# Kernel tuning notes

Measured on AMD Instinct MI355X. Metric: run time of the kernel, lower is better.

The kernel has to match this reference:

```python
"""One inference step (DEPTH layers) of a hybrid chunk-causal streaming encoder.

Each layer (sandwich-normalised single mixer sub-layer, two parallel branches):
  h = RMSNorm_pre(x); ONE combined input projection h @ w_in is split into
    gMLP branch (u, v, SiLU gate z_a), band-attention branch (q, k, v, SiLU gate z_b)
    and two per-channel merge gates (g_a, g_b).
  y_a = gelu(u) * SGU(LN(gelu(v))) * silu(z_a)   128-position chunked spatial gating,
        W_s per channel group masked block-causally at CHUNK=64 granularity.
  y_b = BandAttn(q, k, v) * silu(z_b)             each frame reads its own 64-frame chunk and
        the previous 8 chunks, plus a clipped relative-distance bias per head.
  m   = sigmoid(g_a) * (y_a @ w_up_a) + sigmoid(g_b) * (y_b @ w_up_b)
  x   = x + RMSNorm_post(m @ w_out)
  x   = x + sigmoid(x @ w_ple_gate) * (p[i] @ w_ple_proj)

Inputs: x_prompt (BATCH, SEQ, D_MODEL); x_sample (DEC_BATCH, DEC_SEQ, D_MODEL);
  cache_attn_k / cache_attn_v (DEPTH, DEC_BATCH, min(WINDOW, PAST_LEN), N_HEADS, HEAD_DIM)
    = K/V rows of the newest cached frames (positions PAST_LEN-min(WINDOW,PAST_LEN)..PAST_LEN-1);
  p_prompt (DEPTH, BATCH, SEQ, PLE_DIM); p_sample (DEPTH, DEC_BATCH, DEC_SEQ, PLE_DIM); weights.
Returns (y_prompt, y_sample, new_k_prompt, new_v_prompt, new_k_sample, new_v_sample,
         gmlp_v_prompt, gmlp_v_sample):
  y_prompt (BATCH, SEQ, D_MODEL); y_sample (DEC_BATCH, DEC_SEQ, D_MODEL);
  new_k_prompt / new_v_prompt (DEPTH, BATCH, min(WINDOW, SEQ), N_HEADS, HEAD_DIM): newest rows the band can still read;
  new_k_sample / new_v_sample (DEPTH, DEC_BATCH, DEC_SEQ, N_HEADS, HEAD_DIM): rows appended this step;
  gmlp_v_prompt (DEPTH, BATCH, GMLP_CHUNK, D_BRANCH): normalised v rows of the last 128-chunk;
  gmlp_v_sample (DEPTH, DEC_BATCH, DEC_SEQ, D_BRANCH): normalised v rows opening the new 128-chunk.
"""
import jax, jax.numpy as jnp
from jax import lax
import numpy as np

D_MODEL = 4096
BATCH = 8
SEQ = 2048
DEPTH = 1
DEC_BATCH = 32
DEC_SEQ = 16
PAST_LEN = 1024

CHUNK = 64
D_BRANCH = D_MODEL // 2
GMLP_CHUNK = 128
GMLP_GROUPS = 8
GMLP_GDIM = D_BRANCH // GMLP_GROUPS
N_HEADS = 16
HEAD_DIM = D_BRANCH // N_HEADS
PAST_CHUNKS = 8
BAND = (PAST_CHUNKS + 1) * CHUNK
WINDOW = PAST_CHUNKS * CHUNK
REL_CLIP = 128
PLE_DIM = 256
EPS = 1e-6
NEG_INF = -1e30


def _rmsnorm(x, g):
    xf = x.astype(jnp.float32)
    y = xf * lax.rsqrt(jnp.mean(xf * xf, axis=-1, keepdims=True) + EPS)
    return (y * g.astype(jnp.float32)).astype(x.dtype)


def _layernorm(x, g, b):
    xf = x.astype(jnp.float32)
    xc = xf - jnp.mean(xf, axis=-1, keepdims=True)
    y = xc * lax.rsqrt(jnp.mean(xc * xc, axis=-1, keepdims=True) + EPS)
    return (y * g.astype(jnp.float32) + b.astype(jnp.float32)).astype(x.dtype)


def _chunk_causal_mask(n):
    c = jnp.arange(n) // CHUNK
    return c[None, :] <= c[:, None]


def _rel_bias(rel_bias, d):
    idx = jnp.clip(d, -REL_CLIP, REL_CLIP) + REL_CLIP
    return jnp.take(rel_bias.astype(jnp.float32), idx, axis=1)


def _project_in(x, pre_g, w_in):
    h = _rmsnorm(x, pre_g)
    sizes = [D_BRANCH] * 7 + [D_MODEL] * 2
    offs = [int(o) for o in np.cumsum(sizes)[:-1]]
    return jnp.split(h @ w_in, offs, axis=-1)


def _gmlp_uv(u, v, ln_g, ln_b):
    u = jax.nn.gelu(u, approximate=False)
    vn = _layernorm(jax.nn.gelu(v, approximate=False), ln_g, ln_b)
    return u, vn


def _sgu_prompt(vn, w_s, b_s):
    B, S, _ = vn.shape
    n = S // GMLP_CHUNK
    w = jnp.where(_chunk_causal_mask(GMLP_CHUNK)[None], w_s, 0)
    vg = vn.reshape(B, n, GMLP_CHUNK, GMLP_GROUPS, GMLP_GDIM)
    out = jnp.einsum('gij,bnjgc->bnigc', w, vg) + b_s.T[None, None, :, :, None]
    return out.reshape(B, S, D_BRANCH)


def _sgu_sample(vn, w_s, b_s):
    B, T, _ = vn.shape
    w = jnp.where(_chunk_causal_mask(T)[None], w_s[:, :T, :T], 0)
    vg = vn.reshape(B, T, GMLP_GROUPS, GMLP_GDIM)
    out = jnp.einsum('gij,bjgc->bigc', w, vg) + b_s[:, :T].T[None, :, :, None]
    return out.reshape(B, T, D_BRANCH)


def _band_attention_prompt(q, k, v, rel_bias):
    B, S, H, Dh = q.shape
    n_c = S // CHUNK
    qc = (q * (Dh ** -0.5)).reshape(B, n_c, CHUNK, H, Dh)
    pad = ((0, 0), (WINDOW, 0), (0, 0), (0, 0))
    kc = jnp.pad(k, pad).reshape(B, n_c + PAST_CHUNKS, CHUNK, H, Dh)
    vc = jnp.pad(v, pad).reshape(B, n_c + PAST_CHUNKS, CHUNK, H, Dh)
    scores = jnp.concatenate(
        [jnp.einsum('bcqhd,bckhd->bhcqk', qc, kc[:, s:s + n_c]) for s in range(PAST_CHUNKS + 1)],
        axis=-1).astype(jnp.float32)
    q_off = jnp.arange(CHUNK)
    k_off = jnp.arange(BAND) - WINDOW
    bias = _rel_bias(rel_bias, q_off[:, None] - k_off[None, :])
    valid = (jnp.arange(n_c)[:, None] + (jnp.arange(BAND) // CHUNK)[None, :] - PAST_CHUNKS) >= 0
    scores = jnp.where(valid[None, None, :, None, :], scores + bias[None, :, None], NEG_INF)
    probs = jax.nn.softmax(scores, axis=-1).astype(v.dtype)
    out = jnp.einsum('bhcqk,bckhd->bcqhd', probs[..., :CHUNK], vc[:, 0:n_c])
    for s in range(1, PAST_CHUNKS + 1):
        out = out + jnp.einsum('bhcqk,bckhd->bcqhd',
                               probs[..., s * CHUNK:(s + 1) * CHUNK], vc[:, s:s + n_c])
    return out.reshape(B, S, H, Dh)


def _band_attention_sample(q, k_new, v_new, k_cache, v_cache, rel_bias):
    Dh = q.shape[-1]
    T = q.shape[1]
    Lc = k_cache.shape[1]
    keys = jnp.concatenate([k_cache, k_new], axis=1)
    vals = jnp.concatenate([v_cache, v_new], axis=1)
    scores = jnp.einsum('bqhd,bkhd->bhqk', q * (Dh ** -0.5), keys).astype(jnp.float32)
    k_off = jnp.concatenate([jnp.arange(Lc) - Lc, jnp.arange(T)])
    bias = _rel_bias(rel_bias, jnp.arange(T)[:, None] - k_off[None, :])
    probs = jax.nn.softmax(scores + bias[None], axis=-1).astype(vals.dtype)
    return jnp.einsum('bhqk,bkhd->bqhd', probs, vals)


def _merge_and_residual(x, y_a, y_b, g_a, g_b, w_up_a, w_up_b, w_out, post_g):
    m = jax.nn.sigmoid(g_a) * (y_a @ w_up_a) + jax.nn.sigmoid(g_b) * (y_b @ w_up_b)
    return x + _rmsnorm(m @ w_out, post_g)


def _ple(x, p, w_pg, w_pp):
    return x + jax.nn.sigmoid(x @ w_pg) * (p @ w_pp)


def _prompt_layer(x, p, pre_g, post_g, w_in, ln_g, ln_b, w_s, b_s, rel_bias,
                  w_up_a, w_up_b, w_out, w_pg, w_pp):
    B, S, _ = x.shape
    u, v, z_a, q, k, val, z_b, g_a, g_b = _project_in(x, pre_g, w_in)
    u, vn = _gmlp_uv(u, v, ln_g, ln_b)
    y_a = u * _sgu_prompt(vn, w_s, b_s) * jax.nn.silu(z_a)
    qh = q.reshape(B, S, N_HEADS, HEAD_DIM)
    kh = k.reshape(B, S, N_HEADS, HEAD_DIM)
    vh = val.reshape(B, S, N_HEADS, HEAD_DIM)
    y_b = _band_attention_prompt(qh, kh, vh, rel_bias).reshape(B, S, D_BRANCH) * jax.nn.silu(z_b)
    x = _merge_and_residual(x, y_a, y_b, g_a, g_b, w_up_a, w_up_b, w_out, post_g)
    x = _ple(x, p, w_pg, w_pp)
    keep = min(WINDOW, S)
    return x, kh[:, S - keep:], vh[:, S - keep:], vn[:, S - GMLP_CHUNK:]


def _sample_layer(x, p, k_cache, v_cache, pre_g, post_g, w_in, ln_g, ln_b, w_s, b_s, rel_bias,
                  w_up_a, w_up_b, w_out, w_pg, w_pp):
    B, T, _ = x.shape
    u, v, z_a, q, k, val, z_b, g_a, g_b = _project_in(x, pre_g, w_in)
    u, vn = _gmlp_uv(u, v, ln_g, ln_b)
    y_a = u * _sgu_sample(vn, w_s, b_s) * jax.nn.silu(z_a)
    qh = q.reshape(B, T, N_HEADS, HEAD_DIM)
    kh = k.reshape(B, T, N_HEADS, HEAD_DIM)
    vh = val.reshape(B, T, N_HEADS, HEAD_DIM)
    y_b = _band_attention_sample(qh, kh, vh, k_cache, v_cache, rel_bias).reshape(B, T, D_BRANCH)
    y_b = y_b * jax.nn.silu(z_b)
    x = _merge_and_residual(x, y_a, y_b, g_a, g_b, w_up_a, w_up_b, w_out, post_g)
    x = _ple(x, p, w_pg, w_pp)
    return x, kh, vh, vn


def setup_inputs(seed: int = 0) -> dict:
    key = jax.random.key(seed)
    ks = jax.random.split(key, 20)

    def nrm(k, shape, scale):
        return jax.random.normal(k, shape, jnp.float32) * scale

    cache_len = min(WINDOW, PAST_LEN)
    d_in = 7 * D_BRANCH + 2 * D_MODEL
    return {
        'x_prompt': nrm(ks[0], (BATCH, SEQ, D_MODEL), 1.0),
        'x_sample': nrm(ks[1], (DEC_BATCH, DEC_SEQ, D_MODEL), 1.0),
        'cache_attn_k': nrm(ks[2], (DEPTH, DEC_BATCH, cache_len, N_HEADS, HEAD_DIM), 1.0),
        'cache_attn_v': nrm(ks[3], (DEPTH, DEC_BATCH, cache_len, N_HEADS, HEAD_DIM), 1.0),
        'p_prompt': nrm(ks[4], (DEPTH, BATCH, SEQ, PLE_DIM), 1.0),
        'p_sample': nrm(ks[5], (DEPTH, DEC_BATCH, DEC_SEQ, PLE_DIM), 1.0),
        'norm_pre_g': 1.0 + nrm(ks[6], (DEPTH, D_MODEL), 0.01),
        'norm_post_g': 1.0 + nrm(ks[7], (DEPTH, D_MODEL), 0.01),
        'w_in': nrm(ks[8], (DEPTH, D_MODEL, d_in), D_MODEL ** -0.5),
        'gmlp_ln_g': 1.0 + nrm(ks[9], (DEPTH, D_BRANCH), 0.01),
        'gmlp_ln_b': nrm(ks[10], (DEPTH, D_BRANCH), 0.01),
        'gmlp_w_s': nrm(ks[11], (DEPTH, GMLP_GROUPS, GMLP_CHUNK, GMLP_CHUNK), 0.5 * GMLP_CHUNK ** -0.5),
        'gmlp_b_s': 1.0 + nrm(ks[12], (DEPTH, GMLP_GROUPS, GMLP_CHUNK), 0.01),
        'attn_rel_bias': nrm(ks[13], (DEPTH, N_HEADS, 2 * REL_CLIP + 1), 0.1),
        'w_up_a': nrm(ks[14], (DEPTH, D_BRANCH, D_MODEL), D_BRANCH ** -0.5),
        'w_up_b': nrm(ks[15], (DEPTH, D_BRANCH, D_MODEL), D_BRANCH ** -0.5),
        'w_out': nrm(ks[16], (DEPTH, D_MODEL, D_MODEL), D_MODEL ** -0.5),
        'w_ple_gate': nrm(ks[17], (DEPTH, D_MODEL, D_MODEL), D_MODEL ** -0.5),
        'w_ple_proj': nrm(ks[18], (DEPTH, PLE_DIM, D_MODEL), PLE_DIM ** -0.5),
    }


def reference(x_prompt, x_sample, cache_attn_k, cache_attn_v, p_prompt, p_sample,
              norm_pre_g, norm_post_g, w_in, gmlp_ln_g, gmlp_ln_b, gmlp_w_s, gmlp_b_s,
              attn_rel_bias, w_up_a, w_up_b, w_out, w_ple_gate, w_ple_proj):
    xp = x_prompt
    xs = x_sample
    kp_l, vp_l, ks_l, vs_l, gp_l, gs_l = [], [], [], [], [], []
    for i in range(DEPTH):
        xp, kp, vp, gp = _prompt_layer(
            xp, p_prompt[i], norm_pre_g[i], norm_post_g[i], w_in[i], gmlp_ln_g[i], gmlp_ln_b[i],
            gmlp_w_s[i], gmlp_b_s[i], attn_rel_bias[i], w_up_a[i], w_up_b[i], w_out[i],
            w_ple_gate[i], w_ple_proj[i])
        xs, kn, vn, gn = _sample_layer(
            xs, p_sample[i], cache_attn_k[i], cache_attn_v[i], norm_pre_g[i], norm_post_g[i],
            w_in[i], gmlp_ln_g[i], gmlp_ln_b[i], gmlp_w_s[i], gmlp_b_s[i], attn_rel_bias[i],
            w_up_a[i], w_up_b[i], w_out[i], w_ple_gate[i], w_ple_proj[i])
        kp_l.append(kp)
        vp_l.append(vp)
        ks_l.append(kn)
        vs_l.append(vn)
        gp_l.append(gp)
        gs_l.append(gn)
    new_k_prompt = jnp.stack(kp_l)
    new_v_prompt = jnp.stack(vp_l)
    new_k_sample = jnp.stack(ks_l)
    new_v_sample = jnp.stack(vs_l)
    gmlp_v_prompt = jnp.stack(gp_l)
    gmlp_v_sample = jnp.stack(gs_l)
    return (xp, xs, new_k_prompt, new_v_prompt, new_k_sample, new_v_sample, gmlp_v_prompt, gmlp_v_sample)
```

## Files before the change

### kernel.hip

```cpp
#include <hip/hip_runtime.h>
#include <cstdio>
#include <cstdint>

#ifndef MK_N_LAUNCHES
#define MK_N_LAUNCHES 1
#endif

constexpr int DM = 4096, DBR = 2048, NB = 8, SEQ = 2048, DECB = 32, DECT = 16;
constexpr int MP = NB * SEQ, MS = DECB * DECT, M = MP + MS;
constexpr int NIN = 7 * DBR + 2 * DM;
constexpr int NH = 16, HD = 128, PLE = 256, NGRP = 8, GCH = 128, GDIM = 256, CACHE = 512, NREL = 257;
constexpr float EPS = 1e-6f;
constexpr size_t OFF_Y = 0, OFF_KP = (size_t)M * DM, OFF_VP = OFF_KP + (size_t)NB * 512 * DBR, OFF_KS = OFF_VP + (size_t)NB * 512 * DBR,
                 OFF_VS = OFF_KS + (size_t)MS * DBR, OFF_GP = OFF_VS + (size_t)MS * DBR, OFF_GS = OFF_GP + (size_t)NB * GCH * DBR, OUT_TOTAL = OFF_GS + (size_t)MS * DBR;
constexpr size_t MiB = 1u << 20;
constexpr size_t WS_CTL = 0, CTL_ZERO_BYTES = 1 * MiB;
constexpr size_t WS_WIN = 1 * MiB, WS_WUA = 177 * MiB, WS_WUB = 193 * MiB, WS_WOUT = 209 * MiB, WS_WPG = 241 * MiB, WS_WPP = 273 * MiB, WS_WS = 275 * MiB, WS_PB = 276 * MiB;
constexpr size_t WS_H = 285 * MiB;
constexpr size_t WS_SEG = 417 * MiB;
constexpr size_t SEG2K = (size_t)M * DBR * 2;
constexpr size_t WS_P = 1143 * MiB, WS_SLAB = 1275 * MiB, WS_END = 1339 * MiB;
constexpr size_t WS_MBUF = WS_SEG, WS_T = WS_SEG + 2 * SEG2K, WS_X1B = WS_SEG + 4 * SEG2K;
static_assert(SEG2K == 66 * MiB && WS_SEG + 7 * SEG2K + 4 * SEG2K == WS_P && WS_H + 2 * SEG2K == WS_SEG, "ws map");
constexpr int CW_TMO = 0, CW_BAR = 4096;

#define GAS __attribute__((address_space(1)))
#define LAS __attribute__((address_space(3)))
typedef unsigned short bf16;
typedef unsigned v4u __attribute__((ext_vector_type(4)));
typedef unsigned v2u __attribute__((ext_vector_type(2)));
typedef float f32x4 __attribute__((ext_vector_type(4)));
typedef float f32x2 __attribute__((ext_vector_type(2)));
typedef float f32x16 __attribute__((ext_vector_type(16)));
typedef short bf16x8 __attribute__((ext_vector_type(8)));
typedef short s16x4 __attribute__((ext_vector_type(4)));
typedef GAS unsigned gu32;
#define RLX_AGENT __ATOMIC_RELAXED, __HIP_MEMORY_SCOPE_AGENT
#define LDS_WAIT() asm volatile("s_waitcnt lgkmcnt(0)" ::: "memory")
#define VM_WAIT() asm volatile("s_waitcnt vmcnt(0)" ::: "memory")

typedef __bf16 bf16x2_t __attribute__((ext_vector_type(2)));
__device__ __forceinline__ unsigned cvt_pk_bf16(float lo, float hi) { const f32x2 v = {lo, hi}; return __builtin_bit_cast(unsigned, __builtin_convertvector(v, bf16x2_t)); }
__device__ __forceinline__ float bf_lo(unsigned w) { return __uint_as_float(w << 16); }
__device__ __forceinline__ float bf_hi(unsigned w) { return __uint_as_float(w & 0xffff0000u); }
__device__ __forceinline__ float bf2f(bf16 b) { return __uint_as_float(((unsigned)b) << 16); }
__device__ __forceinline__ float sigmoid_f(float v) { return __builtin_amdgcn_rcpf(1.0f + __builtin_amdgcn_exp2f(-1.4426950408889634f * v)); }
__device__ __forceinline__ float silu_f(float v) { return v * sigmoid_f(v); }
__device__ __forceinline__ f32x2 gelu_pk(f32x2 v) {
    const f32x2 av = __builtin_elementwise_abs(v), d = av * 0.2316418882f + 1.0f;
    f32x2 t; t.x = __builtin_amdgcn_rcpf(d.x); t.y = __builtin_amdgcn_rcpf(d.y);
    f32x2 q = t * 0.5307027145f + (-0.7265760135f); q = q * t + 0.7107068705f; q = q * t + (-0.142248368f); q = q * t + 0.127414796f; q = q * t;
    const f32x2 s = (v * v) * (-0.72134752044f);
    f32x2 e; e.x = __builtin_amdgcn_exp2f(s.x); e.y = __builtin_amdgcn_exp2f(s.y);
    const f32x2 m = v * (q * e), r = v - m;
    f32x2 o; o.x = v.x < 0.f ? m.x : r.x; o.y = v.y < 0.f ? m.y : r.y; return o;
}
__device__ __forceinline__ float wave_sum(float v) {
#pragma unroll
    for (int o = 1; o < 64; o <<= 1) v += __shfl_xor(v, o);
    return v;
}

namespace pg8 {
#define PG8_LAS __attribute__((address_space(3)))
typedef unsigned short bf16_t;
constexpr int BM = 256, BK = 64, HALF = 128, HTB = HALF * BK * 2, STAGE_BYTES = 8 * HTB, NXCD = 8, WGM = 8;
__host__ __device__ __forceinline__ int lds_byte(int r, int c) { const int st = (r >> 4) * 2 + (c >> 5), rr = r & 15, cc = c & 31, ob = rr * 64 + cc * 2; return st * 1024 + (ob ^ (((ob >> 9) & 1) << 5)); }
__host__ __device__ __forceinline__ void stage_rc(int b, int& R, int& C) { const int st = b / 1024, sb = b % 1024, swz = sb ^ (((sb >> 9) & 1) << 5); R = (st >> 1) * 16 + swz / 64; C = (st & 1) * 32 + (swz % 64) / 2; }
__host__ __device__ __forceinline__ int perm32(int rho) { const int n = rho >> 4, i = rho & 15; return 8 * (i >> 2) + 4 * n + (i & 3); }

struct Unit { int pm, pn, seg, kind, ks, nt; const char* a; const char* b; };
struct Order {
    const bf16_t *A, *Bt, *A2, *Bt2; int lda, ldb;
    int nMf, nN, nfull, G, c, nseg, ntf, nsub, nslice, nts, pm_sub0, nf_c, sub_first = 0, w0 = 0;
    __device__ void init(const bf16_t* A_, const bf16_t* Bt_, const bf16_t* A2_, const bf16_t* Bt2_, int lda_, int ldb_, int Mfull, int N_, int Kseg, int nseg_, int G_, int c_, int Msub, int nslice_, int pm_sub0_) {
        A = A_; Bt = Bt_; A2 = A2_; Bt2 = Bt2_; lda = lda_; ldb = ldb_; nMf = Mfull / BM; nN = N_ / BM; nfull = nMf * nN; G = G_; c = c_; nseg = nseg_; ntf = Kseg / BK;
        nslice = nslice_; nsub = (Msub / BM) * nN * nslice_; nts = nslice_ ? (Kseg * nseg_ / nslice_) / BK : 0; pm_sub0 = pm_sub0_;
        nf_c = (c < nfull) ? (nfull - c + G - 1) / G : 0;
    }
    __device__ void set_range(int w0_, int w1_) { w0 = w0_; const int cnt = w1_ - w0_; nf_c = (c >= 0 && c < cnt) ? (cnt - c + G - 1) / G : 0; }
    __device__ bool next(int i_, Unit& u) const {
        int i = i_; const size_t tA = (size_t)BM * lda * 2, tB = (size_t)BM * ldb * 2;
        const int ns_c = (c < nsub) ? (nsub - c + G - 1) / G : 0;
        if (sub_first) { if (i_ < ns_c) i = nf_c * nseg + i_; else { i = i_ - ns_c; if (i >= nf_c * nseg) return false; } }
        if (i < nf_c * nseg) {
            const int r = (nseg == 2) ? (i >> 1) : i; u.seg = (nseg == 2) ? (i & 1) : 0; u.kind = 0; u.ks = 0; u.nt = ntf;
            int wgid = w0 + r * G + c; { const int q = nfull / NXCD, rr = nfull % NXCD, xcd = wgid % NXCD, off = wgid / NXCD; wgid = (xcd < rr ? xcd * (q + 1) : rr * (q + 1) + (xcd - rr) * q) + off; }
            const int nig = WGM * nN, gid = wgid / nig, fm = gid * WGM, gsz = (nMf - fm) < WGM ? (nMf - fm) : WGM;
            u.pm = fm + ((wgid % nig) % gsz); u.pn = (wgid % nig) / gsz;
            u.a = (const char*)(u.seg ? A2 : A) + (size_t)u.pm * tA; u.b = (const char*)(u.seg ? Bt2 : Bt) + (size_t)u.pn * tB; return true;
        }
        const long sidx = (long)(nf_c + (i - nf_c * nseg)) * G + c - nfull;
        if (sidx < 0 || sidx >= nsub) return false;
        const int s = (int)sidx, ks = s % nslice, tile = s / nslice, sps = nslice / nseg;
        u.kind = 1; u.ks = ks; u.nt = nts; u.pn = tile % nN; u.pm = pm_sub0 + tile / nN; u.seg = ks / sps;
        const size_t kofs = (size_t)(ks % sps) * nts * BK * 2;
        u.a = (const char*)(u.seg ? A2 : A) + (size_t)u.pm * tA + kofs; u.b = (const char*)(u.seg ? Bt2 : Bt) + (size_t)u.pn * tB + kofs; return true;
    }
};

template <class Epi, bool ALIGN_EPI = true>
__device__ __forceinline__ void gemm_phase(PG8_LAS unsigned char* lds, const Order& S, const Epi& E) {
    const int tid = threadIdx.x, wid = __builtin_amdgcn_readfirstlane(tid >> 6), lane = tid & 63, wr = wid >> 2, wc = wid & 3, fr = lane & 15, fq = lane >> 4;
    unsigned voffA[2], voffB[2];
#pragma unroll
    for (int i = 0; i < 2; ++i) { int R, C; stage_rc(tid * 16 + i * 8192, R, C); const int Rb = Epi::PERM ? ((R & ~31) + perm32(R & 31)) : R;
        voffA[i] = (unsigned)(R * S.lda + C) * 2u; voffB[i] = (unsigned)(Rb * S.ldb + C) * 2u; }
    const size_t kstep = (size_t)(BK * 2);
    const size_t hstepA = (size_t)HALF * S.lda * 2, hstepB = (size_t)HALF * S.ldb * 2;
    const unsigned ldsw = (unsigned)wid * 1024u;
    const int aoff = lds_byte(wr * 64 + fr, fq * 8), boff = lds_byte(wc * 32 + fr, fq * 8);
#define PG8_SA(b, h) (((b) * 2 + (h)) * HTB)
#define PG8_SB(b, h) ((4 + (b) * 2 + (h)) * HTB)
#define PG8_STAGE(bufoff, gbase, voff) do { _Pragma("unroll") for (int _i = 0; _i < 2; ++_i) \
        __builtin_amdgcn_global_load_lds((const unsigned*)((const char*)(gbase) + (voff)[_i]), (PG8_LAS unsigned*)(lds + (bufoff) + ldsw + _i * 8192), 16, 0, 0); } while (0)
#define PG8_LDA(dst, b, h) do { _Pragma("unroll") for (int m = 0; m < 4; ++m) _Pragma("unroll") for (int k = 0; k < 2; ++k) dst[m][k] = *(const PG8_LAS bf16x8*)(lds + PG8_SA(b, h) + aoff + m * 2048 + k * 1024); } while (0)
#define PG8_LDB(dst, b, h) do { _Pragma("unroll") for (int n = 0; n < 2; ++n) _Pragma("unroll") for (int k = 0; k < 2; ++k) dst[n][k] = *(const PG8_LAS bf16x8*)(lds + PG8_SB(b, h) + boff + n * 2048 + k * 1024); } while (0)
#define PG8_MMA(ai, bj, At, Bt) do { __builtin_amdgcn_sched_barrier(0); __builtin_amdgcn_s_setprio(1); _Pragma("unroll") for (int m = 0; m < 4; ++m) _Pragma("unroll") for (int n = 0; n < 2; ++n) _Pragma("unroll") for (int k = 0; k < 2; ++k) \
        acc[ai][bj][m][n] = __builtin_amdgcn_mfma_f32_16x16x32_bf16(Bt[n][k], At[m][k], acc[ai][bj][m][n], 0, 0, 0); __builtin_amdgcn_s_setprio(0); __builtin_amdgcn_sched_barrier(0); } while (0)
#define PG8_WAIT_V(n) asm volatile("s_waitcnt vmcnt(" #n ")" ::: "memory")
#define PG8_WAIT_L(n) asm volatile("s_waitcnt lgkmcnt(" #n ")" ::: "memory")
#define PG8_BAR __builtin_amdgcn_s_barrier()
#define PG8_SCHED __builtin_amdgcn_sched_barrier(0)
    Unit cur, nxt; int ui = 0;
    if (!S.next(0, cur)) return;
    f32x4 acc[2][2][4][2];
#pragma unroll
    for (int a = 0; a < 2; ++a)
#pragma unroll
        for (int b = 0; b < 2; ++b)
#pragma unroll
            for (int m = 0; m < 4; ++m)
#pragma unroll
                for (int n = 0; n < 2; ++n) acc[a][b][m][n] = (f32x4){0.f, 0.f, 0.f, 0.f};
    bf16x8 At[4][2], B0[2][2], B1[2][2];
    const char* cA = cur.a; const char* cB = cur.b;
    PG8_STAGE(PG8_SB(0, 0), cB, voffB); PG8_STAGE(PG8_SB(0, 1), cB + hstepB, voffB); PG8_STAGE(PG8_SA(0, 0), cA, voffA); PG8_STAGE(PG8_SA(0, 1), cA + hstepA, voffA);
    if (wr == 1) PG8_BAR;
    PG8_WAIT_V(2); PG8_BAR;
    PG8_STAGE(PG8_SB(1, 0), cB + kstep, voffB); PG8_STAGE(PG8_SA(1, 0), cA + kstep, voffA); PG8_STAGE(PG8_SB(1, 1), cB + hstepB + kstep, voffB);
    PG8_WAIT_V(6); PG8_BAR;
    for (;;) {
        const bool has_next = S.next(ui + 1, nxt);
        const char* nA = has_next ? nxt.a : cA; const char* nB = has_next ? nxt.b : cB;
        const int nt = cur.nt;
        for (int t = 0; t < nt; t += 2) {
            const bool last = (t == nt - 2);
            const char* a1 = cA + (size_t)(t + 1) * kstep;
            const char* a2 = last ? nA : cA + (size_t)(t + 2) * kstep; const char* b2 = last ? nB : cB + (size_t)(t + 2) * kstep;
            const char* a3 = a2 + kstep; const char* b3 = b2 + kstep;
            PG8_LDB(B0, 0, 0); PG8_LDB(B1, 0, 1); PG8_SCHED; PG8_LDA(At, 0, 0); PG8_STAGE(PG8_SA(1, 1), a1 + hstepA, voffA);
            PG8_WAIT_V(8); PG8_WAIT_L(0); PG8_BAR; PG8_MMA(0, 0, At, B0); PG8_MMA(0, 1, At, B1); PG8_BAR; PG8_SCHED;
            PG8_LDA(At, 0, 1); PG8_STAGE(PG8_SB(0, 0), b2, voffB); PG8_STAGE(PG8_SB(0, 1), b2 + hstepB, voffB); PG8_STAGE(PG8_SA(0, 0), a2, voffA);
            PG8_WAIT_V(8); PG8_WAIT_L(0); PG8_BAR; PG8_MMA(1, 0, At, B0); PG8_MMA(1, 1, At, B1); PG8_BAR; PG8_SCHED;
            PG8_LDB(B0, 1, 0); PG8_LDB(B1, 1, 1); PG8_SCHED; PG8_LDA(At, 1, 0); PG8_STAGE(PG8_SA(0, 1), a2 + hstepA, voffA);
            PG8_WAIT_V(8); PG8_WAIT_L(0); PG8_BAR; PG8_MMA(0, 0, At, B0); PG8_MMA(0, 1, At, B1); PG8_BAR; PG8_SCHED;
            PG8_LDA(At, 1, 1); PG8_STAGE(PG8_SB(1, 0), b3, voffB); PG8_STAGE(PG8_SB(1, 1), b3 + hstepB, voffB); PG8_STAGE(PG8_SA(1, 0), a3, voffA);
            PG8_WAIT_V(8); PG8_WAIT_L(0); PG8_BAR; PG8_MMA(1, 0, At, B0); PG8_MMA(1, 1, At, B1); PG8_BAR; PG8_SCHED;
        }
        if (ALIGN_EPI) { if (wr == 0) PG8_BAR; }
        E(acc, cur, wr, wc, fr, fq);
        if (!has_next) break;
        if (!(Epi::TWOSEG && nxt.seg == 1)) {
#pragma unroll
        for (int a = 0; a < 2; ++a)
#pragma unroll
            for (int b = 0; b < 2; ++b)
#pragma unroll
                for (int m = 0; m < 4; ++m)
#pragma unroll
                    for (int n = 0; n < 2; ++n) acc[a][b][m][n] = (f32x4){0.f, 0.f, 0.f, 0.f};
        }
        cur = nxt; cA = nA; cB = nB; ++ui;
        if (ALIGN_EPI) { if (wr == 1) PG8_BAR; }
    }
    PG8_WAIT_V(0);
    if (!ALIGN_EPI) { if (wr == 0) PG8_BAR; }
    PG8_BAR;
#undef PG8_SA
#undef PG8_SB
#undef PG8_STAGE
#undef PG8_LDA
#undef PG8_LDB
#undef PG8_MMA
#undef PG8_WAIT_V
#undef PG8_WAIT_L
#undef PG8_BAR
#undef PG8_SCHED
}

template <bool PERM_>
__device__ __forceinline__ void slab_store(const f32x4 (&acc)[2][2][4][2], const Unit& u, int wr, int wc, int fr, int fq, bf16_t* slab, int pm_sub0, const bf16_t* Gt, const bf16_t* Gt2 = nullptr) {
    const int rloc = (u.pm - pm_sub0) * BM + wr * 64 + fr, grow = u.pm * BM + wr * 64 + fr;
    bf16_t* sb = slab + (size_t)u.ks * (512 * DM);
#pragma unroll
    for (int ai = 0; ai < 2; ++ai)
#pragma unroll
        for (int m = 0; m < 4; ++m) {
#pragma unroll
            for (int bj = 0; bj < 2; ++bj) {
                if (PERM_) { const int col = u.pn * BM + bj * HALF + wc * 32 + 8 * fq; f32x4 v0 = acc[ai][bj][m][0], v1 = acc[ai][bj][m][1];
                    if (Gt) { const v4u b = *(const v4u*)(Gt + (size_t)(grow + ai * HALF + m * 16) * DM + col); v0 *= (f32x4){bf_lo(b.x), bf_hi(b.x), bf_lo(b.y), bf_hi(b.y)}; v1 *= (f32x4){bf_lo(b.z), bf_hi(b.z), bf_lo(b.w), bf_hi(b.w)}; }
                    if (Gt2) { const v4u b = *(const v4u*)(Gt2 + (size_t)(grow + ai * HALF + m * 16) * DM + col); v0 *= (f32x4){bf_lo(b.x), bf_hi(b.x), bf_lo(b.y), bf_hi(b.y)}; v1 *= (f32x4){bf_lo(b.z), bf_hi(b.z), bf_lo(b.w), bf_hi(b.w)}; }
                    v4u w; w.x = cvt_pk_bf16(v0[0], v0[1]); w.y = cvt_pk_bf16(v0[2], v0[3]); w.z = cvt_pk_bf16(v1[0], v1[1]); w.w = cvt_pk_bf16(v1[2], v1[3]);
                    *(v4u*)(sb + (size_t)(rloc + ai * HALF + m * 16) * DM + col) = w; }
                else {
#pragma unroll
                    for (int n = 0; n < 2; ++n) { const int col = u.pn * BM + bj * HALF + wc * 32 + 16 * n + 4 * fq; const f32x4 v = acc[ai][bj][m][n];
                        v2u w; w.x = cvt_pk_bf16(v[0], v[1]); w.y = cvt_pk_bf16(v[2], v[3]); *(v2u*)(sb + (size_t)(rloc + ai * HALF + m * 16) * DM + col) = w; } }
            }
            asm volatile("" ::: "memory"); }
}
struct EpiStore {
    static constexpr bool PERM = true, TWOSEG = false;
    bf16_t* O; int ldc; bf16_t* slab; int pm_sub0;
    __device__ __forceinline__ void operator()(f32x4 (&acc)[2][2][4][2], const Unit& u, int wr, int wc, int fr, int fq) const {
        if (u.kind == 1) { slab_store<true>(acc, u, wr, wc, fr, fq, slab, pm_sub0, nullptr); return; }
        const int row0 = u.pm * BM + wr * 64 + fr, col0 = u.pn * BM + wc * 32 + 8 * fq;
#pragma unroll
        for (int ai = 0; ai < 2; ++ai)
#pragma unroll
            for (int m = 0; m < 4; ++m) { bf16_t* rowp = O + (size_t)(row0 + ai * HALF + m * 16) * ldc + col0;
#pragma unroll
                for (int bj = 0; bj < 2; ++bj) { const f32x4 v0 = acc[ai][bj][m][0], v1 = acc[ai][bj][m][1];
                    v4u w; w.x = cvt_pk_bf16(v0[0], v0[1]); w.y = cvt_pk_bf16(v0[2], v0[3]); w.z = cvt_pk_bf16(v1[0], v1[1]); w.w = cvt_pk_bf16(v1[2], v1[3]);
                    *(v4u*)(rowp + bj * HALF) = w; } }
    }
};
struct EpiIn {
    static constexpr bool PERM = true, TWOSEG = false;
    bf16_t* seg0; float* out; int pmo;
    template <int ACT, bool F32OUT>
    __device__ __forceinline__ void run(const f32x4 (&acc)[2][2][4][2], bf16_t* O, int ldc, int row0, int col0, float* fo) const {
#pragma unroll
        for (int ai = 0; ai < 2; ++ai)
#pragma unroll
            for (int m = 0; m < 4; ++m) { bf16_t* rowp = O + (size_t)(row0 + ai * HALF + m * 16) * ldc + col0;
#pragma unroll
                for (int bj = 0; bj < 2; ++bj) { f32x4 v0 = acc[ai][bj][m][0], v1 = acc[ai][bj][m][1];
                    if (F32OUT) { float* fp = fo + (size_t)(ai * HALF + m * 16) * DBR + bj * HALF; *(f32x4*)fp = v0; *(f32x4*)(fp + 4) = v1; }
                    if (ACT == 1) { f32x2 a = gelu_pk((f32x2){v0[0], v0[1]}), b = gelu_pk((f32x2){v0[2], v0[3]}), c = gelu_pk((f32x2){v1[0], v1[1]}), d = gelu_pk((f32x2){v1[2], v1[3]});
                        v0 = (f32x4){a.x, a.y, b.x, b.y}; v1 = (f32x4){c.x, c.y, d.x, d.y}; }
                    if (ACT == 2) {
#pragma unroll
                        for (int j = 0; j < 4; ++j) { v0[j] = silu_f(v0[j]); v1[j] = silu_f(v1[j]); } }
                    if (ACT == 3) {
#pragma unroll
                        for (int j = 0; j < 4; ++j) { v0[j] = sigmoid_f(v0[j]); v1[j] = sigmoid_f(v1[j]); } }
                    v4u w; w.x = cvt_pk_bf16(v0[0], v0[1]); w.y = cvt_pk_bf16(v0[2], v0[3]); w.z = cvt_pk_bf16(v1[0], v1[1]); w.w = cvt_pk_bf16(v1[2], v1[3]);
                    *(v4u*)(rowp + bj * HALF) = w; } }
    }
    template <int KIND  >
    __device__ __forceinline__ void run_pair(const f32x4 (&acc)[2][2][4][2], bf16_t* O1, bf16_t* O2, int ldc, int row0, int ch0) const {
#pragma unroll
        for (int ai = 0; ai < 2; ++ai)
#pragma unroll
            for (int m = 0; m < 4; ++m) { const size_t ro = (size_t)(row0 + ai * HALF + m * 16) * ldc + ch0;
#pragma unroll
                for (int bj = 0; bj < 2; ++bj) { const f32x4 v0 = acc[ai][bj][m][0], v1 = acc[ai][bj][m][1];
                    if (KIND == 0) { const f32x2 a = gelu_pk((f32x2){v0[0], v0[1]}), b = gelu_pk((f32x2){v0[2], v0[3]});
                        v2u w; w.x = cvt_pk_bf16(a.x * silu_f(v1[0]), a.y * silu_f(v1[1])); w.y = cvt_pk_bf16(b.x * silu_f(v1[2]), b.y * silu_f(v1[3]));
                        *(v2u*)(O1 + ro + bj * (HALF / 2)) = w; }
                    else { float r[4], sb[4];
#pragma unroll
                        for (int j = 0; j < 4; ++j) { const float ea = __builtin_amdgcn_exp2f(-1.4426950408889634f * v0[j]), eb = __builtin_amdgcn_exp2f(-1.4426950408889634f * v1[j]);
                            sb[j] = __builtin_amdgcn_rcpf(1.0f + eb); r[j] = (1.0f + eb) * __builtin_amdgcn_rcpf(1.0f + ea); }
                        v2u w1, w2; w1.x = cvt_pk_bf16(r[0], r[1]); w1.y = cvt_pk_bf16(r[2], r[3]); w2.x = cvt_pk_bf16(sb[0], sb[1]); w2.y = cvt_pk_bf16(sb[2], sb[3]);
                        *(v2u*)(O1 + ro + bj * (HALF / 2)) = w1; *(v2u*)(O2 + ro + bj * (HALF / 2)) = w2; } } }
    }
    __device__ __forceinline__ void operator()(f32x4 (&acc)[2][2][4][2], const Unit& u, int wr, int wc, int fr, int fq) const {
        const int pn = u.pn, pm = u.pm + pmo, rloc = wr * 64 + fr, row0 = pm * BM + rloc;
        if (pn >= 56) { const int ch0 = (pn - 56) * HALF + wc * 16 + 4 * fq;
            run_pair<1>(acc, seg0 + (size_t)7 * M * DBR, seg0 + (size_t)7 * M * DBR + (size_t)M * DM, DM, row0, ch0); return; }
        if (pn < 16) { run_pair<0>(acc, seg0, nullptr, DBR, row0, pn * HALF + wc * 16 + 4 * fq); return; }
        if (pn < 24) { run<1, false>(acc, seg0 + (size_t)M * DBR, DBR, row0, (pn - 16) * BM + wc * 32 + 8 * fq, nullptr); return; }
        const int s = pn >> 3, col0 = (pn & 7) * BM + wc * 32 + 8 * fq; bf16_t* O = seg0 + (size_t)s * M * DBR;
        if (s == 6) { run<2, false>(acc, O, DBR, row0, col0, nullptr); return; }
        if (s == 3) { run<0, false>(acc, O, DBR, row0, col0, nullptr); return; }
        float* fo = nullptr;
        if (pm >= 64) fo = out + (s == 4 ? OFF_KS : OFF_VS) + (size_t)((pm - 64) * BM + rloc) * DBR + col0;
        else if ((pm & 7) >= 6) fo = out + (s == 4 ? OFF_KP : OFF_VP) + (size_t)((pm >> 3) * 512 + ((pm & 7) - 6) * BM + rloc) * DBR + col0;
        if (fo) run<0, true>(acc, O, DBR, row0, col0, fo); else run<0, false>(acc, O, DBR, row0, col0, nullptr);
    }
};
struct EpiMerge {
    static constexpr bool PERM = true, TWOSEG = true;
    const bf16_t* SGA; const bf16_t* SGB; bf16_t* O;
    __device__ __forceinline__ void operator()(f32x4 (&acc)[2][2][4][2], const Unit& u, int wr, int wc, int fr, int fq) const {
        const int row0 = u.pm * BM + wr * 64 + fr, col0 = u.pn * BM + wc * 32 + 8 * fq;
#define MG_OFF(it) ((size_t)(row0 + ((it) >> 2) * HALF + ((it) & 3) * 16) * DM + col0)
        if (u.seg == 0) {
            v4u ga[2][2];
            { const size_t off = MG_OFF(0); ga[0][0] = *(const v4u*)(SGA + off); ga[0][1] = *(const v4u*)(SGA + off + HALF); }
#pragma unroll
            for (int it = 0; it < 8; ++it) { const int ai = it >> 2, m = it & 3, cb = it & 1, nb = cb ^ 1;
                if (it + 1 < 8) { const size_t off = MG_OFF(it + 1); ga[nb][0] = *(const v4u*)(SGA + off); ga[nb][1] = *(const v4u*)(SGA + off + HALF); }
                asm volatile("" ::: "memory");
#pragma unroll
                for (int bj = 0; bj < 2; ++bj) { const v4u a = ga[cb][bj];
                    acc[ai][bj][m][0] *= (f32x4){bf_lo(a.x), bf_hi(a.x), bf_lo(a.y), bf_hi(a.y)}; acc[ai][bj][m][1] *= (f32x4){bf_lo(a.z), bf_hi(a.z), bf_lo(a.w), bf_hi(a.w)}; }
                asm volatile("" ::: "memory"); }
        } else {
            v4u gb[2][2];
            { const size_t off = MG_OFF(0); gb[0][0] = *(const v4u*)(SGB + off); gb[0][1] = *(const v4u*)(SGB + off + HALF); }
#pragma unroll
            for (int it = 0; it < 8; ++it) { const int ai = it >> 2, m = it & 3, cb = it & 1, nb = cb ^ 1;
                if (it + 1 < 8) { const size_t off = MG_OFF(it + 1); gb[nb][0] = *(const v4u*)(SGB + off); gb[nb][1] = *(const v4u*)(SGB + off + HALF); }
                asm volatile("" ::: "memory");
                const size_t off = MG_OFF(it);
#pragma unroll
                for (int bj = 0; bj < 2; ++bj) { const v4u b = gb[cb][bj];
                    const f32x4 v0 = acc[ai][bj][m][0] * (f32x4){bf_lo(b.x), bf_hi(b.x), bf_lo(b.y), bf_hi(b.y)}, v1 = acc[ai][bj][m][1] * (f32x4){bf_lo(b.z), bf_hi(b.z), bf_lo(b.w), bf_hi(b.w)};
                    v4u w; w.x = cvt_pk_bf16(v0[0], v0[1]); w.y = cvt_pk_bf16(v0[2], v0[3]); w.z = cvt_pk_bf16(v1[0], v1[1]); w.w = cvt_pk_bf16(v1[2], v1[3]);
                    *(v4u*)(O + off + bj * HALF) = w; }
                asm volatile("" ::: "memory"); }
        }
#undef MG_OFF
    }
};
struct EpiMergeSub {
    static constexpr bool PERM = true, TWOSEG = false;
    const bf16_t* SGA; const bf16_t* SGB; bf16_t* slab; int pm_sub0;
    __device__ __forceinline__ void operator()(f32x4 (&acc)[2][2][4][2], const Unit& u, int wr, int wc, int fr, int fq) const {
        slab_store<true>(acc, u, wr, wc, fr, fq, slab, pm_sub0, SGB, u.seg ? nullptr : SGA);
    }
};
struct EpiFinal {
    static constexpr bool PERM = false, TWOSEG = false;
    float* Y; const bf16_t* P; bf16_t* slab; int pm_sub0; const bf16_t* XB;
    __device__ __forceinline__ void operator()(f32x4 (&acc)[2][2][4][2], const Unit& u, int wr, int wc, int fr, int fq) const {
        if (u.kind == 1) { slab_store<false>(acc, u, wr, wc, fr, fq, slab, pm_sub0, nullptr); return; }
        const int row0 = u.pm * BM + wr * 64 + fr, col0 = u.pn * BM + wc * 32 + 4 * fq;
#define FN_OFF(it) ((size_t)(row0 + ((it) >> 2) * HALF + ((it) & 3) * 16) * DM + col0)
        v2u xv[2][4], pv[2][4];
        { const size_t off = FN_OFF(0);
#pragma unroll
          for (int q = 0; q < 4; ++q) { const size_t o2 = off + (q >> 1) * HALF + (q & 1) * 16; xv[0][q] = *(const v2u*)(XB + o2); pv[0][q] = *(const v2u*)(P + o2); } }
#pragma unroll
        for (int it = 0; it < 8; ++it) { const int ai = it >> 2, m = it & 3, cb = it & 1, nb = cb ^ 1;
            if (it + 1 < 8) { const size_t off = FN_OFF(it + 1);
#pragma unroll
                for (int q = 0; q < 4; ++q) { const size_t o2 = off + (q >> 1) * HALF + (q & 1) * 16; xv[nb][q] = *(const v2u*)(XB + o2); pv[nb][q] = *(const v2u*)(P + o2); } }
            asm volatile("" ::: "memory");
            const size_t off = FN_OFF(it);
#pragma unroll
            for (int q = 0; q < 4; ++q) { const int bj = q >> 1, n = q & 1; const size_t o2 = off + bj * HALF + n * 16; const v2u x1 = xv[cb][q], p = pv[cb][q]; const f32x4 a = acc[ai][bj][m][n];
                f32x4 y; y[0] = bf_lo(x1.x) + sigmoid_f(a[0]) * bf_lo(p.x); y[1] = bf_hi(x1.x) + sigmoid_f(a[1]) * bf_hi(p.x); y[2] = bf_lo(x1.y) + sigmoid_f(a[2]) * bf_lo(p.y); y[3] = bf_hi(x1.y) + sigmoid_f(a[3]) * bf_hi(p.y);
                *(f32x4*)(Y + o2) = y; }
            asm volatile("" ::: "memory"); }
#undef FN_OFF
    }
};
}

namespace att {
constexpr float SCALE = 0.08838834764831845f, THR = 8.f;
constexpr int SHM = 16384;
constexpr int OFF_V = 0, OFF_K = 2 * SHM, OFF_TAB = 4 * SHM, OFF_WS = 4 * SHM + 2048, LDS_NEED = OFF_WS + 8 * 256;
#define KSWZ(row, colB) ((row) * 256 + ((colB) ^ (((row) & 7) << 4)))
#define SBAR() __builtin_amdgcn_sched_barrier(0)
__device__ __forceinline__ int v_st(int k, int c) { const int kk = (k & ~0xC) | ((k & 4) << 1) | ((k & 8) >> 1); return ((kk >> 3) * 4 + (c >> 5)) * 512 + ((kk & 7) * 32 + (c & 31)) * 2; }
__device__ __forceinline__ int v_rd_base(int lane) { return ((lane & 3) << 3) | (((lane >> 2) & 3) << 6) | (((lane >> 4) & 1) << 5) | (((lane >> 5) & 1) << 8); }
constexpr int v_rd_off(int d0, int ks, int half) { return d0 * 512 + ks * 4096 + half * 2048; }
__device__ __forceinline__ int crow(int r, int hi) { return (r & 3) + 8 * (r >> 2) + 4 * hi; }
__device__ __forceinline__ void partialSM(f32x16& p0, f32x16& p1, float& m_reg, float& mn, float& alpha) {
    float pmax = p0[0];
#pragma unroll
    for (int r = 1; r < 16; ++r) pmax = fmaxf(pmax, p0[r]);
#pragma unroll
    for (int r = 0; r < 16; ++r) pmax = fmaxf(pmax, p1[r]);
    { auto rr = __builtin_amdgcn_permlane32_swap(__float_as_uint(pmax), __float_as_uint(pmax), false, false);
      pmax = fmaxf(__uint_as_float(rr[0]), __uint_as_float(rr[1])); }
    constexpr float C2 = 1.4426950408889634f * SCALE;
    if (__builtin_expect(__all((pmax - m_reg) * SCALE <= THR), 1)) { mn = m_reg; alpha = 1.f; }
    else { mn = fmaxf(m_reg, pmax); alpha = __builtin_amdgcn_exp2f((m_reg - mn) * C2); m_reg = mn; }
    const float mnL = -mn * C2;
#pragma unroll
    for (int r = 0; r < 16; ++r) p0[r] = fmaf(p0[r], C2, mnL);
#pragma unroll
    for (int r = 0; r < 16; ++r) p1[r] = fmaf(p1[r], C2, mnL);
#pragma unroll
    for (int r = 0; r < 16; ++r) p0[r] = __builtin_amdgcn_exp2f(p0[r]);
}
__device__ __forceinline__ void finishSM(f32x16& p0, f32x16& p1, float alpha, float& l_reg, bf16x8& pa0, bf16x8& pa1, bf16x8& pa2, bf16x8& pa3) {
#pragma unroll
    for (int r = 0; r < 16; ++r) p1[r] = __builtin_amdgcn_exp2f(p1[r]);
    float ps = 0;
#pragma unroll
    for (int r = 0; r < 16; ++r) ps += p0[r];
#pragma unroll
    for (int r = 0; r < 16; ++r) ps += p1[r];
    { auto rr = __builtin_amdgcn_permlane32_swap(__float_as_uint(ps), __float_as_uint(ps), false, false);
      ps = __uint_as_float(rr[0]) + __uint_as_float(rr[1]); }
    l_reg = l_reg * alpha + ps;
#define PK4(P, B_, OUT) do { unsigned a0 = cvt_pk_bf16(P[B_+0], P[B_+1]), a1 = cvt_pk_bf16(P[B_+2], P[B_+3]);                          \
        unsigned b0 = cvt_pk_bf16(P[B_+4], P[B_+5]), b1 = cvt_pk_bf16(P[B_+6], P[B_+7]);                                             \
        auto r0 = __builtin_amdgcn_permlane32_swap(a0, b0, false, false); auto r1 = __builtin_amdgcn_permlane32_swap(a1, b1, false, false); \
        v4u w = {r0[0], r1[0], r0[1], r1[1]}; OUT = *reinterpret_cast<bf16x8*>(&w); } while (0)
    PK4(p0, 0, pa0); PK4(p0, 8, pa1); PK4(p1, 0, pa2); PK4(p1, 8, pa3);
#undef PK4
}
template <int KB>
__device__ __forceinline__ void qkt(f32x16& p0, f32x16& p1, const char* K_lds, int r32, int hi, const bf16x8* qr) {
    const char* kb[4];
#pragma unroll
    for (int dd = 0; dd < 4; ++dd) kb[dd] = K_lds + KB * SHM + KSWZ(r32, (dd * 16 + hi * 8) * 2);
#pragma unroll
    for (int hf = 0; hf < 2; ++hf) {
        bf16x8 f0[4], f1[4];
#pragma unroll
        for (int dd = 0; dd < 4; ++dd) { const char* a = kb[dd] + hf * 128; f0[dd] = *reinterpret_cast<const bf16x8*>(a); f1[dd] = *reinterpret_cast<const bf16x8*>(a + 32 * 256); }
        asm volatile("s_waitcnt lgkmcnt(0)" ::: "memory"); SBAR();
#pragma unroll
        for (int dd = 0; dd < 4; ++dd) { p0 = __builtin_amdgcn_mfma_f32_32x32x16_bf16(f0[dd], qr[hf * 4 + dd], p0, 0, 0, 0); p1 = __builtin_amdgcn_mfma_f32_32x32x16_bf16(f1[dd], qr[hf * 4 + dd], p1, 0, 0, 0); }
    }
}
template <int VB>
__device__ __forceinline__ void pv_tile(f32x16* o, int vb0, bf16x8 pa0, bf16x8 pa1, bf16x8 pa2, bf16x8 pa3) {
#define TRRD(dst, off) asm volatile("ds_read_b64_tr_b16 %0, %1 offset:%2" : "=&v"(dst) : "v"(vb0), "i"(off) : "memory")
#define PV_KS(ks, PA) do { s16x4 l0, l1, l2, l3, h0, h1, h2, h3; constexpr int b_ = VB * SHM + v_rd_off(0, ks, 0); \
        TRRD(l0, b_); TRRD(h0, b_ + 2048); TRRD(l1, b_ + 512); TRRD(h1, b_ + 512 + 2048); TRRD(l2, b_ + 1024); TRRD(h2, b_ + 1024 + 2048); TRRD(l3, b_ + 1536); TRRD(h3, b_ + 1536 + 2048); \
        asm volatile("s_waitcnt lgkmcnt(0)" ::: "memory"); SBAR();   \
        o[0] = __builtin_amdgcn_mfma_f32_32x32x16_bf16(PA, (bf16x8){l0[0], l0[1], l0[2], l0[3], h0[0], h0[1], h0[2], h0[3]}, o[0], 0, 0, 0);   \
        o[1] = __builtin_amdgcn_mfma_f32_32x32x16_bf16(PA, (bf16x8){l1[0], l1[1], l1[2], l1[3], h1[0], h1[1], h1[2], h1[3]}, o[1], 0, 0, 0);   \
        o[2] = __builtin_amdgcn_mfma_f32_32x32x16_bf16(PA, (bf16x8){l2[0], l2[1], l2[2], l2[3], h2[0], h2[1], h2[2], h2[3]}, o[2], 0, 0, 0);   \
        o[3] = __builtin_amdgcn_mfma_f32_32x32x16_bf16(PA, (bf16x8){l3[0], l3[1], l3[2], l3[3], h3[0], h3[1], h3[2], h3[3]}, o[3], 0, 0, 0); } while (0)
    PV_KS(0, pa0); PV_KS(1, pa1); PV_KS(2, pa2); PV_KS(3, pa3);
#undef PV_KS
#undef TRRD
}

__device__ __forceinline__ void prompt_units(char* lds, const bf16* Q, const bf16* Kt, const bf16* Vt, const bf16* SZB, bf16* YB, const float* rel, int it0, int stride, int nit) {
    const int tid = threadIdx.x, wid = __builtin_amdgcn_readfirstlane(tid >> 6), lane = tid & 63, r32 = lane & 31, hi = lane >> 5;
    char* V_lds = lds + OFF_V; char* K_lds = lds + OFF_K; float* tab = (float*)(lds + OFF_TAB);
    float* wsx = (float*)(lds + OFF_WS) + wid * 64; float* li_l = wsx, * al_l = wsx + 32;
    const int sr = tid >> 4, sc = (tid & 15) * 8, vst0 = v_st(sr, sc), vst1 = v_st(32 + sr, sc), kws = KSWZ(sr, sc * 2);
    const int vb0 = (int)(uintptr_t)V_lds + v_rd_base(lane);
    const int qo = 32 * (wid & 1) + r32;
    if (it0 >= nit) return;
    bf16x8 qr[8], st_k0, st_k1, st_v0, st_v1;
#define JLO(qb_) ((4 * (qb_) - 8) > 0 ? (4 * (qb_) - 8) : 0)
#define QLOAD(b_, h_, qb_) do { const bf16* qp_ = Q + (size_t)((b_) * SEQ + (qb_) * 256 + wid * 32 + r32) * DBR + (h_) * HD; \
        _Pragma("unroll") for (int d0 = 0; d0 < 8; ++d0) qr[d0] = *reinterpret_cast<const bf16x8*>(qp_ + d0 * 16 + hi * 8); } while (0)
#define SLOAD(Kp, Vp, k0) do { st_v0 = *reinterpret_cast<const bf16x8*>((Vp) + (size_t)((k0) + sr) * DBR); st_v1 = *reinterpret_cast<const bf16x8*>((Vp) + (size_t)((k0) + 32 + sr) * DBR); \
                               st_k0 = *reinterpret_cast<const bf16x8*>((Kp) + (size_t)((k0) + sr) * DBR); st_k1 = *reinterpret_cast<const bf16x8*>((Kp) + (size_t)((k0) + 32 + sr) * DBR); } while (0)
#define SWRITE(bf) do { *(bf16x8*)(V_lds + (bf) * SHM + vst0) = st_v0; *(bf16x8*)(V_lds + (bf) * SHM + vst1) = st_v1; \
                        *(bf16x8*)(K_lds + (bf) * SHM + kws) = st_k0; *(bf16x8*)(K_lds + (bf) * SHM + kws + 32 * 256) = st_k1; } while (0)
    int it = it0, hprev = -1;
    { const int qb = it >> 7, bh = it & 127, b = bh >> 4, h = bh & 15;
      QLOAD(b, h, qb); SLOAD(Kt + (size_t)(b * SEQ) * DBR + h * HD + sc, Vt + (size_t)(b * SEQ) * DBR + h * HD + sc, JLO(qb) * 64);
      if (tid < NREL) tab[tid] = rel[h * NREL + tid] * (1.0f / SCALE); hprev = h;
      SWRITE(0); __syncthreads(); }
    for (;;) {
        const int qb = it >> 7, bh = it & 127, b = bh >> 4, h = bh & 15;
        const int rowbase = b * SEQ + qb * 256;
        const int j_lo = JLO(qb), NT = 4 * qb + 4 - j_lo;
        const int cw = 4 * qb + (wid >> 1);
        const bf16* Kh = Kt + (size_t)(b * SEQ) * DBR + h * HD + sc; const bf16* Vh = Vt + (size_t)(b * SEQ) * DBR + h * HD + sc;
        float m_reg = -1e30f, l_reg = 0.f; f32x16 o[4] = {};
        const float tab256 = tab[256];
#define STEP(t, BUF) do { \
        if ((t) + 1 < NT) SLOAD(Kh, Vh, (j_lo + (t) + 1) * 64); \
        const int cd = cw - (j_lo + (t)); \
        if (cd >= 0 && cd <= 8) { \
            f32x16 p0, p1; \
            if (cd >= 3) { _Pragma("unroll") for (int r = 0; r < 16; ++r) { p0[r] = tab256; p1[r] = tab256; } } \
            else { const int dq = 64 * cd + qo - 4 * hi + 128; \
                _Pragma("unroll") for (int r = 0; r < 16; ++r) { const int c = (r & 3) + 8 * (r >> 2); int i0 = dq - c, i1 = dq - c - 32; i0 = i0 > 256 ? 256 : i0; i1 = i1 > 256 ? 256 : i1; p0[r] = tab[i0]; p1[r] = tab[i1]; } } \
            SBAR(); qkt<BUF>(p0, p1, K_lds, r32, hi, qr); \
            float mn, al; partialSM(p0, p1, m_reg, mn, al); \
            if (__any(al < 1.f)) { if (hi == 0) al_l[r32] = al; LDS_WAIT(); \
                _Pragma("unroll") for (int d_ = 0; d_ < 4; ++d_) _Pragma("unroll") for (int r = 0; r < 16; ++r) o[d_][r] *= al_l[crow(r, hi)]; } \
            bf16x8 pa0, pa1, pa2, pa3; finishSM(p0, p1, al, l_reg, pa0, pa1, pa2, pa3); SBAR(); \
            pv_tile<BUF>(o, vb0, pa0, pa1, pa2, pa3); \
        } \
        if ((t) + 1 < NT) SWRITE((BUF) ^ 1); \
        __syncthreads(); } while (0)
        for (int t = 0; t < NT; t += 2) { STEP(t, 0); STEP(t + 1, 1); }
#undef STEP
        const int itn = it + stride; const bool more = itn < nit;
        if (more) { const int qbn = itn >> 7, bhn = itn & 127, bn = bhn >> 4, hn = bhn & 15;
            QLOAD(bn, hn, qbn); SLOAD(Kt + (size_t)(bn * SEQ) * DBR + hn * HD + sc, Vt + (size_t)(bn * SEQ) * DBR + hn * HD + sc, JLO(qbn) * 64); }
        if (hi == 0) li_l[r32] = l_reg; LDS_WAIT();
        float rli[16];
#pragma unroll
        for (int r = 0; r < 16; ++r) rli[r] = __builtin_amdgcn_rcpf(li_l[crow(r, hi)]);
        const int odd = r32 & 1;
        unsigned zp[16][2];
#pragma unroll
        for (int r = 0; r < 16; ++r) { const size_t go = (size_t)(rowbase + wid * 32 + crow(r, hi)) * DBR + h * HD + (r32 - odd) + odd * 32;
#pragma unroll
            for (int p = 0; p < 2; ++p) zp[r][p] = *(const unsigned*)(SZB + go + p * 64); }
#pragma unroll
        for (int r = 0; r < 16; ++r) { const size_t go = (size_t)(rowbase + wid * 32 + crow(r, hi)) * DBR + h * HD + (r32 - odd) + odd * 32;
#pragma unroll
            for (int p = 0; p < 2; ++p) { const float va = o[2 * p][r] * rli[r], vb = o[2 * p + 1][r] * rli[r];
                const float keep = odd ? vb : va, recv = __shfl_xor(odd ? va : vb, 1);
                const float lo = odd ? recv : keep, hi_ = odd ? keep : recv;
                *(unsigned*)(YB + go + p * 64) = cvt_pk_bf16(lo * bf_lo(zp[r][p]), hi_ * bf_hi(zp[r][p])); } }
        __syncthreads();
        if (!more) break;
        { const int hn = (itn & 127) & 15; if (hn != hprev) { if (tid < NREL) tab[tid] = rel[hn * NREL + tid] * (1.0f / SCALE); hprev = hn; } }
        SWRITE(0);
        __syncthreads();
        it = itn;
    }
#undef JLO
#undef QLOAD
#undef SLOAD
#undef SWRITE
}

constexpr int S_OFF_P = 0, S_OFF_ML = 8 * 80 * 16 * 4, S_OFF_OW = S_OFF_ML + 8 * 32 * 4 + 0, S_LDS_NEED = S_OFF_OW + 8 * 16 * 128 * 4;
__device__ __forceinline__ void sample_unit(char* lds, const bf16* Q, const bf16* Kt, const bf16* Vt, const bf16* SZB, bf16* YB, const float* ck, const float* cv, const float* rel, int b, int h) {
    const int tid = threadIdx.x, wid = __builtin_amdgcn_readfirstlane(tid >> 6), lane = tid & 63, l15 = lane & 15, kq = lane >> 4;
    float* Pw = (float*)(lds + S_OFF_P) + wid * 80 * 16; float* ML = (float*)(lds + S_OFF_ML); float* OW = (float*)(lds + S_OFF_OW);
    const int rowbase = MP + b * DECT;
    constexpr float L2E = 1.4426950408889634f;
    bf16x8 qf[4];
#pragma unroll
    for (int ks = 0; ks < 4; ++ks) qf[ks] = *reinterpret_cast<const bf16x8*>(Q + (size_t)(rowbase + l15) * DBR + h * HD + ks * 32 + kq * 8);
    const float* relh = rel + h * NREL;
    const int nblk = (wid == 0) ? 5 : 4;
    float sc[5][4];
#pragma unroll
    for (int kb = 0; kb < 5; ++kb) { if (kb < nblk) {
        f32x4 acc = {0.f, 0.f, 0.f, 0.f};
        if (kb < 4) { const float* kp = ck + ((size_t)(b * CACHE + wid * 64 + kb * 16 + l15) * NH + h) * HD + kq * 8;
#pragma unroll
            for (int ks = 0; ks < 4; ++ks) { const f32x4 x0 = *(const f32x4*)(kp + ks * 32), x1 = *(const f32x4*)(kp + ks * 32 + 4);
                v4u w = {cvt_pk_bf16(x0[0], x0[1]), cvt_pk_bf16(x0[2], x0[3]), cvt_pk_bf16(x1[0], x1[1]), cvt_pk_bf16(x1[2], x1[3])};
                acc = __builtin_amdgcn_mfma_f32_16x16x32_bf16(*reinterpret_cast<bf16x8*>(&w), qf[ks], acc, 0, 0, 0); } }
        else { const bf16* kp = Kt + (size_t)(rowbase + l15) * DBR + h * HD + kq * 8;
#pragma unroll
            for (int ks = 0; ks < 4; ++ks) acc = __builtin_amdgcn_mfma_f32_16x16x32_bf16(*reinterpret_cast<const bf16x8*>(kp + ks * 32), qf[ks], acc, 0, 0, 0); }
#pragma unroll
        for (int i = 0; i < 4; ++i) { int d;
            if (kb < 4) d = l15 + CACHE - (wid * 64 + kb * 16 + 4 * kq + i); else d = l15 - (4 * kq + i);
            d = d > 128 ? 128 : d; sc[kb][i] = (acc[i] * SCALE + relh[d + 128]) * L2E; }
    } else {
#pragma unroll
        for (int i = 0; i < 4; ++i) sc[kb][i] = -1e30f; } }
    float mx = -1e30f;
#pragma unroll
    for (int kb = 0; kb < 5; ++kb)
#pragma unroll
        for (int i = 0; i < 4; ++i) mx = fmaxf(mx, sc[kb][i]);
    mx = fmaxf(mx, __shfl_xor(mx, 16)); mx = fmaxf(mx, __shfl_xor(mx, 32));
    float ls = 0.f;
#pragma unroll
    for (int kb = 0; kb < 5; ++kb)
#pragma unroll
        for (int i = 0; i < 4; ++i) { const float p = (kb < nblk) ? __builtin_amdgcn_exp2f(sc[kb][i] - mx) : 0.f; ls += p; if (kb < nblk) Pw[(kb * 16 + 4 * kq + i) * 16 + l15] = p; }
    ls += __shfl_xor(ls, 16); ls += __shfl_xor(ls, 32);
    if (kq == 0) { ML[wid * 32 + l15] = mx; ML[wid * 32 + 16 + l15] = ls; }
    LDS_WAIT();
    f32x2 ov[16];
#pragma unroll
    for (int q = 0; q < 16; ++q) ov[q] = (f32x2){0.f, 0.f};
    const float* vp = cv + ((size_t)(b * CACHE + wid * 64) * NH + h) * HD + 2 * lane;
#pragma unroll 4
    for (int k = 0; k < 64; ++k) { const f32x2 v = *(const f32x2*)(vp + (size_t)k * NH * HD); const f32x4* pr = (const f32x4*)(Pw + k * 16);
#pragma unroll
        for (int q4 = 0; q4 < 4; ++q4) { const f32x4 p = pr[q4];
            ov[4 * q4 + 0] += v * p[0]; ov[4 * q4 + 1] += v * p[1]; ov[4 * q4 + 2] += v * p[2]; ov[4 * q4 + 3] += v * p[3]; } }
    if (wid == 0) {
        for (int k = 0; k < 16; ++k) { const unsigned vw = *(const unsigned*)(Vt + (size_t)(rowbase + k) * DBR + h * HD + 2 * lane); const f32x2 v = {bf_lo(vw), bf_hi(vw)}; const f32x4* pr = (const f32x4*)(Pw + (64 + k) * 16);
#pragma unroll
            for (int q4 = 0; q4 < 4; ++q4) { const f32x4 p = pr[q4];
                ov[4 * q4 + 0] += v * p[0]; ov[4 * q4 + 1] += v * p[1]; ov[4 * q4 + 2] += v * p[2]; ov[4 * q4 + 3] += v * p[3]; } }
    }
#pragma unroll
    for (int q = 0; q < 16; ++q) *(f32x2*)(OW + (wid * 16 + q) * 128 + 2 * lane) = ov[q];
    __syncthreads();
    { const int q = tid >> 5, d = (tid & 31) * 4; float mw[8], Mx = -1e30f;
#pragma unroll
      for (int w = 0; w < 8; ++w) { mw[w] = ML[w * 32 + q]; Mx = fmaxf(Mx, mw[w]); }
      float L = 0.f; f32x4 a = {0.f, 0.f, 0.f, 0.f};
#pragma unroll
      for (int w = 0; w < 8; ++w) { const float e = __builtin_amdgcn_exp2f(mw[w] - Mx); L += e * ML[w * 32 + 16 + q]; a += *(const f32x4*)(OW + (w * 16 + q) * 128 + d) * e; }
      const float rl = 1.0f / L; const size_t go = (size_t)(rowbase + q) * DBR + h * HD + d;
      const v2u z = *(const v2u*)(SZB + go);
      v2u w2; w2.x = cvt_pk_bf16(a[0] * rl * bf_lo(z.x), a[1] * rl * bf_hi(z.x)); w2.y = cvt_pk_bf16(a[2] * rl * bf_lo(z.y), a[3] * rl * bf_hi(z.y));
      *(v2u*)(YB + go) = w2; }
    __syncthreads();
}
}

namespace sgu {
constexpr int PITCH = 272;
constexpr int OFF_VNT = 0, OFF_W = 256 * PITCH, LDS_NEED = OFF_W + 128 * PITCH;
__device__ __forceinline__ void prompt_unit(LAS unsigned char* lds, const bf16* VN, const bf16* UZ, bf16* YA, const bf16* Wm, const float* bs, int b, int n, int g) {
    const int tid = threadIdx.x, wid = __builtin_amdgcn_readfirstlane(tid >> 6), lane = tid & 63, r32 = lane & 31, hi = lane >> 5;
    const int row0 = b * SEQ + n * GCH, c0 = g * GDIM;
#pragma unroll
    for (int it = 0; it < 4; ++it) { const int p = tid + it * 512, r = p >> 4, cpc = p & 15;
        *(LAS v4u*)(lds + OFF_W + r * PITCH + cpc * 16) = *(const v4u*)(Wm + (size_t)g * GCH * GCH + r * GCH + cpc * 8); }
#pragma unroll
    for (int it = 0; it < 4; ++it) { const int cg = wid * 4 + it, jj = lane;
        const v4u a = *(const v4u*)(VN + (size_t)(row0 + 2 * jj) * DBR + c0 + cg * 8), bb = *(const v4u*)(VN + (size_t)(row0 + 2 * jj + 1) * DBR + c0 + cg * 8);
        LAS unsigned char* dst = lds + OFF_VNT + (cg * 8) * PITCH + jj * 4;
        *(LAS unsigned*)(dst + 0 * PITCH) = (a.x & 0xffffu) | (bb.x << 16); *(LAS unsigned*)(dst + 1 * PITCH) = (a.x >> 16) | (bb.x & 0xffff0000u);
        *(LAS unsigned*)(dst + 2 * PITCH) = (a.y & 0xffffu) | (bb.y << 16); *(LAS unsigned*)(dst + 3 * PITCH) = (a.y >> 16) | (bb.y & 0xffff0000u);
        *(LAS unsigned*)(dst + 4 * PITCH) = (a.z & 0xffffu) | (bb.z << 16); *(LAS unsigned*)(dst + 5 * PITCH) = (a.z >> 16) | (bb.z & 0xffff0000u);
        *(LAS unsigned*)(dst + 6 * PITCH) = (a.w & 0xffffu) | (bb.w << 16); *(LAS unsigned*)(dst + 7 * PITCH) = (a.w >> 16) | (bb.w & 0xffff0000u); }
    __syncthreads();
    f32x16 acc[4] = {};
#pragma unroll
    for (int ks = 0; ks < 8; ++ks) {
        const bf16x8 a = *(const LAS bf16x8*)(lds + OFF_VNT + (wid * 32 + r32) * PITCH + (ks * 16 + hi * 8) * 2);
#pragma unroll
        for (int ib = 0; ib < 4; ++ib) { if (ib < 2 && ks >= 4) continue;
            const bf16x8 w = *(const LAS bf16x8*)(lds + OFF_W + (ib * 32 + r32) * PITCH + (ks * 16 + hi * 8) * 2);
            acc[ib] = __builtin_amdgcn_mfma_f32_32x32x16_bf16(a, w, acc[ib], 0, 0, 0); } }
    v2u uu[4][4]; float bsv[4];
#pragma unroll
    for (int ib = 0; ib < 4; ++ib) { const int i = ib * 32 + r32; bsv[ib] = bs[g * GCH + i]; const size_t ro = (size_t)(row0 + i) * DBR + c0 + wid * 32 + 4 * hi;
#pragma unroll
        for (int rq = 0; rq < 4; ++rq) uu[ib][rq] = *(const v2u*)(UZ + ro + 8 * rq); }
#pragma unroll
    for (int ib = 0; ib < 4; ++ib) { const int i = ib * 32 + r32; const float bsi = bsv[ib]; const size_t ro = (size_t)(row0 + i) * DBR + c0 + wid * 32 + 4 * hi;
#pragma unroll
        for (int rq = 0; rq < 4; ++rq) { const size_t go = ro + 8 * rq; const v2u u2 = uu[ib][rq];
            const float y0 = bf_lo(u2.x) * (acc[ib][4 * rq + 0] + bsi), y1 = bf_hi(u2.x) * (acc[ib][4 * rq + 1] + bsi);
            const float y2 = bf_lo(u2.y) * (acc[ib][4 * rq + 2] + bsi), y3 = bf_hi(u2.y) * (acc[ib][4 * rq + 3] + bsi);
            v2u w2; w2.x = cvt_pk_bf16(y0, y1); w2.y = cvt_pk_bf16(y2, y3); *(v2u*)(YA + go) = w2; } }
    __syncthreads();
}
__device__ __forceinline__ void sample_unit(const bf16* VN, const bf16* UZ, bf16* YA, const float* w_s, const float* bs, int b, int iq) {
    const int tid = threadIdx.x, c = tid * 4, g = c >> 8; const int row0 = MP + b * DECT;
    f32x4 v[16];
#pragma unroll
    for (int j = 0; j < 16; ++j) { const v2u x = *(const v2u*)(VN + (size_t)(row0 + j) * DBR + c); v[j] = (f32x4){bf_lo(x.x), bf_hi(x.x), bf_lo(x.y), bf_hi(x.y)}; }
    v2u uq[4];
#pragma unroll
    for (int ii = 0; ii < 4; ++ii) { const size_t go = (size_t)(row0 + iq * 4 + ii) * DBR + c; uq[ii] = *(const v2u*)(UZ + go); }
#pragma unroll
    for (int ii = 0; ii < 4; ++ii) { const int i = iq * 4 + ii; const float* wr = w_s + ((size_t)g * GCH + i) * GCH; const float bsi = bs[g * GCH + i]; f32x4 a = {bsi, bsi, bsi, bsi};
        const size_t go = (size_t)(row0 + i) * DBR + c; const v2u u2 = uq[ii];
#pragma unroll
        for (int j = 0; j < 16; ++j) a += v[j] * wr[j];
        v2u w2; w2.x = cvt_pk_bf16(bf_lo(u2.x) * a[0], bf_hi(u2.x) * a[1]); w2.y = cvt_pk_bf16(bf_lo(u2.y) * a[2], bf_hi(u2.y) * a[3]);
        *(v2u*)(YA + go) = w2; }
}
}

constexpr int NWAVES = 8;
constexpr int N_PHASES = 8;
constexpr int N_LAUNCHES = MK_N_LAUNCHES;
constexpr int RING_OFF = 0, RING_BYTES = 131072;
constexpr int LDSCTL_OFF = 143360, MISC_OFF = LDSCTL_OFF + 320;
constexpr int LDS_BYTES = 147456;
static_assert(att::LDS_NEED <= LDSCTL_OFF && att::S_LDS_NEED <= LDSCTL_OFF && sgu::LDS_NEED <= LDSCTL_OFF && 8 * 64 * 65 * 4 <= LDSCTL_OFF && MISC_OFF + 128 <= LDS_BYTES, "LDS map");

#define XB_TMO      128
#define XB_XCNT(j)  (256  + 64 * (j))
#define XB_XSUB(j)  (1280 + 64 * (j))
#define XB_XGEN(j)  (2304 + 64 * (j))
#define XB_TOP      3328
#define XB_TOPGEN   3392
#define XCD_BAR_WORDS 3456
#define XB_SPIN_CAP (1u << 18)
__device__ __forceinline__ unsigned xb_ld(unsigned* p)              { return __hip_atomic_load(p, __ATOMIC_RELAXED, __HIP_MEMORY_SCOPE_AGENT); }
__device__ __forceinline__ unsigned xb_add(unsigned* p, unsigned v) { return __hip_atomic_fetch_add(p, v, __ATOMIC_RELAXED, __HIP_MEMORY_SCOPE_AGENT); }
__device__ __forceinline__ unsigned xb_xcc_id() { return (unsigned)__builtin_amdgcn_s_getreg((3 << 11) | 20) & 0xFu; }
#define XB_SPIN(cond, bar) do { unsigned _sp = 0; while (cond) { __builtin_amdgcn_s_sleep(1); \
    if ((++_sp & 255u) == 0u) { if (xb_ld(&(bar)[XB_TMO])) break; if (_sp > XB_SPIN_CAP) { atomicAdd(&(bar)[XB_TMO], 1u); break; } } } } while (0)
struct XcdBarrier { unsigned* bar; unsigned x; volatile LAS unsigned* st; };
__device__ __forceinline__ XcdBarrier xcd_barrier_post(unsigned* bar, volatile LAS unsigned* st) {
    XcdBarrier b; b.bar = bar; b.x = xb_xcc_id(); b.st = st;
    if (threadIdx.x == 0) (void)xb_add(&bar[XB_XCNT(b.x)], 1u);
    return b;
}
__device__ __forceinline__ void xcd_barrier_complete(unsigned* bar, unsigned x, unsigned& nloc, unsigned& nx) {
    const unsigned G = gridDim.x * gridDim.y * gridDim.z;
    unsigned sum, cnt, mine, sp = 0u;
    for (;;) {
        sum = 0u; cnt = 0u; mine = 0u;
#pragma unroll
        for (unsigned j = 0; j < 16; ++j) { const unsigned c = xb_ld(&bar[XB_XCNT(j)]); sum += c; cnt += (c > 0u) ? 1u : 0u; mine = (j == x) ? c : mine; }
        if (sum == G) break;
        __builtin_amdgcn_s_sleep(1);
        if ((++sp & 255u) == 0u) { if (xb_ld(&bar[XB_TMO])) break; if (sp > XB_SPIN_CAP) { atomicAdd(&bar[XB_TMO], 1u); break; } }
    }
    nloc = mine > 0u ? mine : 1u; nx = cnt > 0u ? cnt : 1u;
}
__device__ __forceinline__ void xcd_barrier(const XcdBarrier& b) {
    asm volatile("s_waitcnt vmcnt(0)" ::: "memory");
    __syncthreads();
    if (threadIdx.x == 0) {
        unsigned* bar = b.bar;
        __builtin_amdgcn_s_waitcnt(0);
        unsigned nloc = b.st[0], nx = b.st[1];
        if (nloc == 0u) { xcd_barrier_complete(bar, b.x, nloc, nx); b.st[0] = nloc; b.st[1] = nx; }
        const unsigned old = xb_add(&bar[XB_XSUB(b.x)], 1u);
        const unsigned gen = old / nloc;
        if (old + 1u == (gen + 1u) * nloc) {
            __builtin_amdgcn_fence(__ATOMIC_RELEASE, "agent");
            asm volatile("s_waitcnt vmcnt(0)" ::: "memory");
            const unsigned og = xb_add(&bar[XB_TOP], 1u);
            const unsigned tg = og / nx;
            if (og + 1u == (tg + 1u) * nx) xb_add(&bar[XB_TOPGEN], 1u);
            else XB_SPIN(xb_ld(&bar[XB_TOPGEN]) == tg, bar);
            __builtin_amdgcn_fence(__ATOMIC_ACQUIRE, "agent");
            xb_add(&bar[XB_XGEN(b.x)], 1u);
            asm volatile("s_waitcnt vmcnt(0)" ::: "memory");
        } else {
            XB_SPIN(xb_ld(&bar[XB_XGEN(b.x)]) == gen, bar);
            __builtin_amdgcn_fence(__ATOMIC_ACQUIRE, "agent");
            asm volatile("s_waitcnt vmcnt(0)" ::: "memory");
        }
    }
    __syncthreads();
}

__device__ __forceinline__ int win_src_col(int np) {
    if (np < 2 * DBR) { const int c4 = np >> 3, e = np & 3, hf = (np >> 2) & 1; return (hf ? 2 * DBR : 0) + 4 * c4 + e; }
    if (np < 3 * DBR) return np - 2 * DBR + DBR;
    if (np < 7 * DBR) return np;
    { const int m = np - 7 * DBR, c4 = m >> 3, e = m & 3, hf = (m >> 2) & 1; return 7 * DBR + (hf ? DM : 0) + 4 * c4 + e; }
}
template <bool PERMC>
__device__ __forceinline__ void transpose_item(const float* W, int K, int N, bf16* WT, LAS float* scr, int item, int lane) {
    const int nblk = N / 64, kb = item / nblk, nb = item % nblk, k0 = 64 * kb, n0 = 64 * nb;
    const float* src = W + (size_t)k0 * N + (PERMC ? win_src_col(n0 + lane) : n0 + lane);
    float v[64];
#pragma unroll
    for (int i = 0; i < 64; ++i) v[i] = src[(size_t)i * N];
#pragma unroll
    for (int i = 0; i < 64; ++i) scr[i * 65 + lane] = v[i];
    LDS_WAIT(); asm volatile("" ::: "memory");
    const int c = lane & 7;
#pragma unroll
    for (int j = 0; j < 8; ++j) { const int n = (lane >> 3) + 8 * j; const LAS float* s = scr + (8 * c) * 65 + n;
        v4u o; o.x = cvt_pk_bf16(s[0 * 65], s[1 * 65]); o.y = cvt_pk_bf16(s[2 * 65], s[3 * 65]); o.z = cvt_pk_bf16(s[4 * 65], s[5 * 65]); o.w = cvt_pk_bf16(s[6 * 65], s[7 * 65]);
        *(v4u*)(WT + (size_t)(n0 + n) * K + k0 + 8 * c) = o; }
    LDS_WAIT(); asm volatile("" ::: "memory");
}
#define RMS_LOAD(V, xrow_) do { const f32x4* xr_ = (const f32x4*)(xrow_) + lane; _Pragma("unroll") for (int j = 0; j < 16; ++j) V[j] = xr_[64 * j]; } while (0)
#define RMS_PROC(V, orow_) do { float s_ = 0.f; _Pragma("unroll") for (int j = 0; j < 16; ++j) s_ += (V[j].x * V[j].x + V[j].y * V[j].y) + (V[j].z * V[j].z + V[j].w * V[j].w); \
        const float r_ = 1.0f / sqrtf(wave_sum(s_) * (1.f / DM) + EPS); v2u* o8_ = (v2u*)(orow_) + lane; \
        _Pragma("unroll") for (int j = 0; j < 16; ++j) { const f32x4 gg = ((const LAS f32x4*)gl)[lane + 64 * j]; v2u w; w.x = cvt_pk_bf16(V[j].x * r_ * gg.x, V[j].y * r_ * gg.y); w.y = cvt_pk_bf16(V[j].z * r_ * gg.z, V[j].w * r_ * gg.w); o8_[64 * j] = w; } } while (0)

struct Args { const float* in[19]; float* out; unsigned char* ws; int ph_lo, ph_hi, li, pad; };

__global__ void __launch_bounds__(NWAVES * 64, 2) fwd_kernel(Args args) {
    extern __shared__ __attribute__((aligned(16))) unsigned char lds_raw[];
    LAS unsigned char* lds = (LAS unsigned char*)lds_raw;
    const int tid = threadIdx.x, lane = tid & 63, wave = __builtin_amdgcn_readfirstlane(tid >> 6);
    const int G = gridDim.x, bx = blockIdx.x;
    const int vcu = (G % 8 == 0) ? (bx % 8) * (G / 8) + bx / 8 : bx;
    unsigned char* ws = args.ws;
    gu32* ctl = (gu32*)(ws + WS_CTL);
    const float* x_prompt = args.in[0]; const float* x_sample = args.in[1]; const float* cache_k = args.in[2]; const float* cache_v = args.in[3];
    const float* p_prompt = args.in[4]; const float* p_sample = args.in[5]; const float* pre_g = args.in[6]; const float* post_g = args.in[7];
    const float* w_in = args.in[8]; const float* ln_g = args.in[9]; const float* ln_b = args.in[10]; const float* w_s = args.in[11]; const float* b_s = args.in[12];
    const float* rel_bias = args.in[13]; const float* w_up_a = args.in[14]; const float* w_up_b = args.in[15]; const float* w_out = args.in[16];
    const float* w_pg = args.in[17]; const float* w_pp = args.in[18];
    float* out = args.out;
    bf16* WIN_T = (bf16*)(ws + WS_WIN); bf16* WUA_T = (bf16*)(ws + WS_WUA); bf16* WUB_T = (bf16*)(ws + WS_WUB); bf16* WOUT_T = (bf16*)(ws + WS_WOUT);
    bf16* WPG_T = (bf16*)(ws + WS_WPG); bf16* WPP_T = (bf16*)(ws + WS_WPP); bf16* WSM = (bf16*)(ws + WS_WS); bf16* PB = (bf16*)(ws + WS_PB);
    bf16* HB = (bf16*)(ws + WS_H); bf16* YA = (bf16*)(ws + WS_H); bf16* YB = (bf16*)(ws + WS_H + SEG2K);
    bf16* SEG = (bf16*)(ws + WS_SEG);
    bf16* GU = SEG; bf16* GV = SEG + (size_t)M * DBR; bf16* SZA = SEG + (size_t)2 * M * DBR; bf16* QB = SEG + (size_t)3 * M * DBR; bf16* KB = SEG + (size_t)4 * M * DBR;
    bf16* VB = SEG + (size_t)5 * M * DBR; bf16* SZB = SEG + (size_t)6 * M * DBR; bf16* SGA = SEG + (size_t)7 * M * DBR; bf16* SGB = SGA + (size_t)M * DM;
    bf16* SLAB = (bf16*)(ws + WS_SLAB); bf16* PBUF = (bf16*)(ws + WS_P); bf16* MBUF = (bf16*)(ws + WS_MBUF); bf16* TB = (bf16*)(ws + WS_T); bf16* X1B = (bf16*)(ws + WS_X1B);

    for (int u = tid; u < (LDS_BYTES - LDSCTL_OFF) / 4; u += NWAVES * 64) ((LAS unsigned*)(lds + LDSCTL_OFF))[u] = 0u;
    __syncthreads();
    volatile LAS unsigned* MISC = (volatile LAS unsigned*)(lds + MISC_OFF);
    XcdBarrier bar; bar.bar = (unsigned*)(ctl + CW_BAR); bar.x = 0; bar.st = nullptr;
    if (N_LAUNCHES == 1) bar = xcd_barrier_post((unsigned*)(ctl + CW_BAR), MISC + 8);
#define GRID_BAR() do { if (N_LAUNCHES == 1) xcd_barrier(bar); } while (0)
    const int lo = args.ph_lo, hi = args.ph_hi;
#define IN(k) (lo <= (k) && (k) < hi)
#define BOTH(k) (IN(k) && IN((k) + 1))
    const int gw = vcu * NWAVES + wave, NGW = G * NWAVES;

    if (IN(0)) {
        LAS float* scr = (LAS float*)(lds + wave * (64 * 65 * 4));
        constexpr int I_IN = (DM / 64) * (NIN / 64), I_UP = (DBR / 64) * (DM / 64), I_SQ = (DM / 64) * (DM / 64), I_PP = (PLE / 64) * (DM / 64);
        constexpr int NITEMS = I_IN + 2 * I_UP + 2 * I_SQ + I_PP;
        for (int it = gw; it < NITEMS; it += NGW) {
            int r = it;
            if (r < I_IN) { transpose_item<true>(w_in, DM, NIN, WIN_T, scr, r, lane); continue; } r -= I_IN;
            if (r < I_UP) { transpose_item<false>(w_up_a, DBR, DM, WUA_T, scr, r, lane); continue; } r -= I_UP;
            if (r < I_UP) { transpose_item<false>(w_up_b, DBR, DM, WUB_T, scr, r, lane); continue; } r -= I_UP;
            if (r < I_SQ) { transpose_item<false>(w_out, DM, DM, WOUT_T, scr, r, lane); continue; } r -= I_SQ;
            if (r < I_SQ) { transpose_item<false>(w_pg, DM, DM, WPG_T, scr, r, lane); continue; } r -= I_SQ;
            transpose_item<false>(w_pp, PLE, DM, WPP_T, scr, r, lane);
        }
        { __syncthreads();
          LAS float* gl = (LAS float*)lds;
          for (int i = tid; i < DM / 4; i += NWAVES * 64) ((LAS f32x4*)gl)[i] = ((const f32x4*)pre_g)[i];
          __syncthreads();
#define XROW(m_) ((m_) < MP ? x_prompt + (size_t)(m_) * DM : x_sample + (size_t)((m_) - MP) * DM)
          const int m0 = (NGW == 2048 ? ((gw + 1024) & 2047) : gw);
          f32x4 va[16], vb[16];
          if (m0 < M) RMS_LOAD(va, XROW(m0));
          for (int m = m0; m < M; m += 2 * NGW) {
              if (m + NGW < M) RMS_LOAD(vb, XROW(m + NGW));
              asm volatile("" ::: "memory");
              RMS_PROC(va, HB + (size_t)m * DM);
              if (m + NGW < M) { if (m + 2 * NGW < M) RMS_LOAD(va, XROW(m + 2 * NGW));
                  asm volatile("" ::: "memory");
                  RMS_PROC(vb, HB + (size_t)(m + NGW) * DM); } }
#undef XROW
        }
        { const int gt = vcu * 512 + tid, NT_ = G * 512;
          for (int i = gt; i < M * PLE / 4; i += NT_) { const int m = (i * 4) / PLE; const f32x4 v = (m < MP) ? ((const f32x4*)p_prompt)[i] : ((const f32x4*)p_sample)[i - MP * PLE / 4];
              v2u w; w.x = cvt_pk_bf16(v.x, v.y); w.y = cvt_pk_bf16(v.z, v.w); ((v2u*)PB)[i] = w; }
          for (int i = gt; i < NGRP * GCH * GCH; i += NT_) { const int ii = (i >> 7) & 127, jj = i & 127; const float v = ((jj >> 6) <= (ii >> 6)) ? w_s[i] : 0.f; WSM[i] = (bf16)(cvt_pk_bf16(v, 0.f) & 0xffffu); } }
        if (BOTH(0)) GRID_BAR();
    }
    if (IN(1)) {
#pragma unroll 1
        for (int pass = 0; pass < 2; ++pass) {
            const int pmo = pass ? MP / 256 : 0; const bf16* Ap = HB + (size_t)pmo * 256 * DM;
            pg8::Order S; S.init(Ap, WIN_T, Ap, WIN_T, DM, DM, pass ? MS : MP, NIN, DM, 1, G, bx, 0, 0, 0);
            pg8::EpiIn E{SEG, out, pmo};
            pg8::gemm_phase<pg8::EpiIn, false>(lds + RING_OFF, S, E);
        }
#pragma unroll 1
        for (int part = 0; part < 2; ++part) {
            const bool split = (G == 256);
            pg8::Order S; S.init(PB, WPP_T, PB, WPP_T, PLE, PLE, M, DM, PLE, 1, (split && !part) ? 80 : G, (split && !part) ? bx - 176 : bx, 0, 0, 0);
            if (split) S.set_range(part ? 800 : 0, part ? 1056 : 800); else if (part) S.set_range(0, 0);
            pg8::EpiStore E{PBUF, DM, nullptr, 0};
            pg8::gemm_phase<pg8::EpiStore>(lds + RING_OFF, S, E);
        }
        if (BOTH(1)) GRID_BAR();
    }
    if (IN(2)) {
        f32x4 lg[4][2], lb[4][2];
#pragma unroll
        for (int j = 0; j < 4; ++j) { const int c = (lane + 64 * j) * 8; lg[j][0] = *(const f32x4*)(ln_g + c); lg[j][1] = *(const f32x4*)(ln_g + c + 4); lb[j][0] = *(const f32x4*)(ln_b + c); lb[j][1] = *(const f32x4*)(ln_b + c + 4); }
        for (int m = gw; m < M; m += NGW) {
            v4u* rp = (v4u*)(GV + (size_t)m * DBR) + lane;
            float v[32]; float s = 0.f;
#pragma unroll
            for (int j = 0; j < 4; ++j) { const v4u w = rp[64 * j]; v[8 * j + 0] = bf_lo(w.x); v[8 * j + 1] = bf_hi(w.x); v[8 * j + 2] = bf_lo(w.y); v[8 * j + 3] = bf_hi(w.y);
                v[8 * j + 4] = bf_lo(w.z); v[8 * j + 5] = bf_hi(w.z); v[8 * j + 6] = bf_lo(w.w); v[8 * j + 7] = bf_hi(w.w); }
#pragma unroll
            for (int j = 0; j < 32; ++j) s += v[j];
            const float mean = wave_sum(s) * (1.f / DBR); float s2 = 0.f;
#pragma unroll
            for (int j = 0; j < 32; ++j) { v[j] -= mean; s2 += v[j] * v[j]; }
            const float rstd = 1.0f / sqrtf(wave_sum(s2) * (1.f / DBR) + EPS);
            float* fo = nullptr;
            if (m >= MP) fo = out + OFF_GS + (size_t)(m - MP) * DBR; else if ((m & (SEQ - 1)) >= SEQ - GCH) fo = out + OFF_GP + (size_t)((m >> 11) * GCH + (m & (SEQ - 1)) - (SEQ - GCH)) * DBR;
#pragma unroll
            for (int j = 0; j < 4; ++j) { const int c = (lane + 64 * j) * 8; const f32x4 g0 = lg[j][0], g1 = lg[j][1], b0 = lb[j][0], b1 = lb[j][1];
                f32x4 y0, y1; y0[0] = v[8 * j + 0] * rstd * g0[0] + b0[0]; y0[1] = v[8 * j + 1] * rstd * g0[1] + b0[1]; y0[2] = v[8 * j + 2] * rstd * g0[2] + b0[2]; y0[3] = v[8 * j + 3] * rstd * g0[3] + b0[3];
                y1[0] = v[8 * j + 4] * rstd * g1[0] + b1[0]; y1[1] = v[8 * j + 5] * rstd * g1[1] + b1[1]; y1[2] = v[8 * j + 6] * rstd * g1[2] + b1[2]; y1[3] = v[8 * j + 7] * rstd * g1[3] + b1[3];
                if (fo) { *(f32x4*)(fo + c) = y0; *(f32x4*)(fo + c + 4) = y1; }
                v4u w; w.x = cvt_pk_bf16(y0[0], y0[1]); w.y = cvt_pk_bf16(y0[2], y0[3]); w.z = cvt_pk_bf16(y1[0], y1[1]); w.w = cvt_pk_bf16(y1[2], y1[3]); rp[64 * j] = w; }
        }
        if (BOTH(2)) GRID_BAR();
    }
    if (IN(3)) {
        att::prompt_units((char*)lds_raw, QB, KB, VB, SZB, YB, rel_bias, bx, G, NB * NH * 8);
        for (int it = bx; it < DECB * NH; it += G) att::sample_unit((char*)lds_raw, QB, KB, VB, SZB, YB, cache_k, cache_v, rel_bias, it >> 4, it & 15);
        for (int it = bx; it < NB * 16 * NGRP; it += G) sgu::prompt_unit(lds, GV, GU, YA, WSM, b_s, it >> 7, (it >> 3) & 15, it & 7);
        for (int it = bx; it < DECB * 4; it += (G == 256 ? 128 : G)) { if (G == 256 && bx >= 128) break; sgu::sample_unit(GV, GU, YA, w_s, b_s, it >> 2, it & 3); }
        if (BOTH(3)) GRID_BAR();
    }
    if (IN(4)) {
        { pg8::Order S; S.init(YA, WUA_T, YB, WUB_T, DBR, DBR, MP, DM, DBR, 2, G, bx, 0, 0, 0);
          pg8::EpiMerge E{SGA, SGB, MBUF};
          pg8::gemm_phase<pg8::EpiMerge>(lds + RING_OFF, S, E); }
        { pg8::Order S; S.init(YA, WUA_T, YB, WUB_T, DBR, DBR, 0, DM, DBR, 2, G, bx, MS, 8, MP / 256);
          pg8::EpiMergeSub E{SGA, SGB, SLAB, MP / 256};
          pg8::gemm_phase<pg8::EpiMergeSub>(lds + RING_OFF, S, E); }
        GRID_BAR();
        for (int i = vcu * 512 + tid; i < MS * DM / 8; i += G * 512) { f32x4 a0 = {0.f, 0.f, 0.f, 0.f}, a1 = a0;
#pragma unroll
            for (int k = 0; k < 8; ++k) { const v4u p = *(const v4u*)(SLAB + (size_t)k * (MS * DM) + (size_t)i * 8); a0 += (f32x4){bf_lo(p.x), bf_hi(p.x), bf_lo(p.y), bf_hi(p.y)}; a1 += (f32x4){bf_lo(p.z), bf_hi(p.z), bf_lo(p.w), bf_hi(p.w)}; }
            v4u w; w.x = cvt_pk_bf16(a0[0], a0[1]); w.y = cvt_pk_bf16(a0[2], a0[3]); w.z = cvt_pk_bf16(a1[0], a1[1]); w.w = cvt_pk_bf16(a1[2], a1[3]);
            *(v4u*)(MBUF + (size_t)MP * DM + (size_t)i * 8) = w; }
        if (BOTH(4)) GRID_BAR();
    }
    if (IN(5)) {
        pg8::Order S; S.init(MBUF, WOUT_T, MBUF, WOUT_T, DM, DM, MP, DM, DM, 1, G, bx, MS, 8, MP / 256); S.sub_first = bx & 1;
        pg8::EpiStore E{TB, DM, SLAB, MP / 256};
        pg8::gemm_phase<pg8::EpiStore>(lds + RING_OFF, S, E);
        if (BOTH(5)) GRID_BAR();
    }
    if (IN(6)) {
        f32x4 pg[8][2];
#pragma unroll
        for (int j = 0; j < 8; ++j) { const int c = (lane + 64 * j) * 8; pg[j][0] = *(const f32x4*)(post_g + c); pg[j][1] = *(const f32x4*)(post_g + c + 4); }
        const bool deal = (NGW == 2048); const int own_s = deal && gw < MS;
        const int r0 = deal ? (gw < MS ? gw * 5 : MS * 5 + (gw - MS) * 9) : gw, nrow = deal ? (gw < MS ? 6 : 9) : (M - gw + NGW - 1) / NGW;
        for (int j = 0; j < nrow; ++j) {
            const int m = deal ? ((own_s && j == 0) ? MP + gw : r0 + j - own_s) : gw + j * NGW;
            const float* xrow = m < MP ? x_prompt + (size_t)m * DM : x_sample + (size_t)(m - MP) * DM;
            f32x4 t0[8], t1[8], x0[8], x1[8]; float s = 0.f;
#pragma unroll
            for (int j = 0; j < 8; ++j) { const int c = (lane + 64 * j) * 8; x0[j] = *(const f32x4*)(xrow + c); x1[j] = *(const f32x4*)(xrow + c + 4); }
            if (m >= MP) {
#pragma unroll
                for (int j = 0; j < 8; ++j) { const int c = (lane + 64 * j) * 8; f32x4 a0 = {0.f, 0.f, 0.f, 0.f}, a1 = a0;
#pragma unroll
                    for (int k = 0; k < 8; ++k) { const v4u p = *(const v4u*)(SLAB + (size_t)k * (MS * DM) + (size_t)(m - MP) * DM + c); a0 += (f32x4){bf_lo(p.x), bf_hi(p.x), bf_lo(p.y), bf_hi(p.y)}; a1 += (f32x4){bf_lo(p.z), bf_hi(p.z), bf_lo(p.w), bf_hi(p.w)}; }
                    t0[j] = a0; t1[j] = a1; }
            } else {
                const v4u* tp = (const v4u*)(TB + (size_t)m * DM) + lane; v4u tw[8];
#pragma unroll
                for (int j = 0; j < 8; ++j) tw[j] = tp[64 * j];
#pragma unroll
                for (int j = 0; j < 8; ++j) { t0[j] = (f32x4){bf_lo(tw[j].x), bf_hi(tw[j].x), bf_lo(tw[j].y), bf_hi(tw[j].y)}; t1[j] = (f32x4){bf_lo(tw[j].z), bf_hi(tw[j].z), bf_lo(tw[j].w), bf_hi(tw[j].w)}; }
            }
#pragma unroll
            for (int j = 0; j < 8; ++j) { const f32x4 a0 = t0[j], a1 = t1[j]; s += (a0[0] * a0[0] + a0[1] * a0[1]) + (a0[2] * a0[2] + a0[3] * a0[3]) + (a1[0] * a1[0] + a1[1] * a1[1]) + (a1[2] * a1[2] + a1[3] * a1[3]); }
            const float r = 1.0f / sqrtf(wave_sum(s) * (1.f / DM) + EPS);
            float* yo = out + OFF_Y + (size_t)m * DM; v4u* xb = (v4u*)(X1B + (size_t)m * DM) + lane;
#pragma unroll
            for (int j = 0; j < 8; ++j) { const int c = (lane + 64 * j) * 8; const f32x4 y0 = x0[j] + t0[j] * r * pg[j][0], y1 = x1[j] + t1[j] * r * pg[j][1];
                if (m >= MP) { *(f32x4*)(yo + c) = y0; *(f32x4*)(yo + c + 4) = y1; }
                v4u w; w.x = cvt_pk_bf16(y0[0], y0[1]); w.y = cvt_pk_bf16(y0[2], y0[3]); w.z = cvt_pk_bf16(y1[0], y1[1]); w.w = cvt_pk_bf16(y1[2], y1[3]); xb[64 * j] = w; }
        }
        if (BOTH(6)) GRID_BAR();
    }
    if (IN(7)) {
        pg8::Order S; S.init(X1B, WPG_T, X1B, WPG_T, DM, DM, MP, DM, DM, 1, G, bx, MS, 8, MP / 256); S.sub_first = bx & 1;
        pg8::EpiFinal E{out + OFF_Y, PBUF, SLAB, MP / 256, X1B};
        pg8::gemm_phase<pg8::EpiFinal>(lds + RING_OFF, S, E);
        GRID_BAR();
        for (int i = vcu * 512 + tid; i < MS * DM / 4; i += G * 512) { f32x4 a = {0.f, 0.f, 0.f, 0.f};
#pragma unroll
            for (int k = 0; k < 8; ++k) { const v2u p = *(const v2u*)(SLAB + (size_t)k * (MS * DM) + (size_t)i * 4); a += (f32x4){bf_lo(p.x), bf_hi(p.x), bf_lo(p.y), bf_hi(p.y)}; }
            float* yp = out + OFF_Y + (size_t)MP * DM + (size_t)i * 4; const f32x4 x1 = *(const f32x4*)yp; const v2u p = *(const v2u*)(PBUF + (size_t)MP * DM + (size_t)i * 4);
            f32x4 y; y[0] = x1[0] + sigmoid_f(a[0]) * bf_lo(p.x); y[1] = x1[1] + sigmoid_f(a[1]) * bf_hi(p.x); y[2] = x1[2] + sigmoid_f(a[2]) * bf_lo(p.y); y[3] = x1[3] + sigmoid_f(a[3]) * bf_hi(p.y);
            *(f32x4*)yp = y; }
    }
#undef IN
#undef BOTH
#undef GRID_BAR
}

extern "C" void kernel_launch(void* const* d_in, const int* in_sizes, int n_in, void* d_out, int out_size, void* d_ws, size_t ws_size, hipStream_t stream) {
    static int grid = 0;
    if (grid == 0) {
        if (n_in != 19 || (size_t)out_size != OUT_TOTAL || ws_size < WS_END) { fprintf(stderr, "kernel_launch: unexpected shapes: n_in %d out %d ws %zu (need %zu)\n", n_in, out_size, ws_size, (size_t)WS_END); grid = -1; return; }
        int dev = 0, cus = 0, per_cu = 0;
        if (hipGetDevice(&dev) != hipSuccess || hipDeviceGetAttribute(&cus, hipDeviceAttributeMultiprocessorCount, dev) != hipSuccess) { grid = -1; return; }
        if (hipFuncSetAttribute((const void*)fwd_kernel, hipFuncAttributeMaxDynamicSharedMemorySize, LDS_BYTES) != hipSuccess) { fprintf(stderr, "kernel_launch: hipFuncSetAttribute failed\n"); grid = -1; return; }
        if (hipOccupancyMaxActiveBlocksPerMultiprocessor(&per_cu, (const void*)fwd_kernel, NWAVES * 64, LDS_BYTES) != hipSuccess || per_cu < 1)
            fprintf(stderr, "kernel_launch: note: occupancy query reports %d workgroups per CU\n", per_cu);
        (void)hipGetLastError();
        grid = cus;
    }
    if (grid < 0) return;
    if (hipMemsetAsync((char*)d_ws + WS_CTL, 0, CTL_ZERO_BYTES, stream) != hipSuccess) return;
    Args a{};
    for (int i = 0; i < 19; ++i) a.in[i] = (const float*)d_in[i];
    a.out = (float*)d_out; a.ws = (unsigned char*)d_ws;
    for (int li = 0; li < N_LAUNCHES; ++li) {
        a.ph_lo = (N_LAUNCHES == 1) ? 0 : li; a.ph_hi = (N_LAUNCHES == 1) ? N_PHASES : li + 1; a.li = li;
        hipLaunchKernelGGL(fwd_kernel, dim3(grid), dim3(NWAVES * 64), LDS_BYTES, stream, a);
        const hipError_t le = hipPeekAtLastError();
        if (le != hipSuccess) { fprintf(stderr, "kernel_launch: launch %d failed: %s\n", li, hipGetErrorName(le)); break; }
    }
}
```

Baseline: 4.726 ms.

## Overhaul attention, SGU streaming, LN prefetch and epilogue store layouts

Reworks several phases of the persistent kernel. Attention staging switches to global_load_lds DMA with double-buffered K/V, and PV transpose reads are interleaved with softmax work in a new step routine. The SGU prompt units become a streaming loop that reuses weights across iterations. The LayerNorm pass prefetches the next row, the epilogues swap lanes to write 16-byte vectors, and the PLE GEMM split point and a gemm_phase template flag are retuned. These changes aim to hide memory latency and widen stores, at the cost of more LDS, more register pressure and more code complexity.

Result: no change. 4.708 ms (-0.4%).

```diff
diff --git a/kernel.hip b/kernel.hip
--- a/kernel.hip
+++ b/kernel.hip
@@ -252,21 +252,26 @@
     }
     template <int KIND  >
     __device__ __forceinline__ void run_pair(const f32x4 (&acc)[2][2][4][2], bf16_t* O1, bf16_t* O2, int ldc, int row0, int ch0) const {
+        const int od = (threadIdx.x >> 4) & 1;
+#define RP_STORE(O_, W_) do { const v2u send_ = od ? W_[0] : W_[1], mine_ = od ? W_[1] : W_[0]; v2u rc_; rc_.x = (unsigned)__shfl_xor((int)send_.x, 16); rc_.y = (unsigned)__shfl_xor((int)send_.y, 16); \
+            const v4u out_ = od ? (v4u){rc_.x, rc_.y, mine_.x, mine_.y} : (v4u){mine_.x, mine_.y, rc_.x, rc_.y}; *(v4u*)((O_) + rp) = out_; } while (0)
 #pragma unroll
         for (int ai = 0; ai < 2; ++ai)
 #pragma unroll
-            for (int m = 0; m < 4; ++m) { const size_t ro = (size_t)(row0 + ai * HALF + m * 16) * ldc + ch0;
+            for (int m = 0; m < 4; ++m) { const size_t rp = (size_t)(row0 + ai * HALF + m * 16) * ldc + ch0 - 4 * od + od * (HALF / 2);
+                v2u wA[2], wB[2];
 #pragma unroll
                 for (int bj = 0; bj < 2; ++bj) { const f32x4 v0 = acc[ai][bj][m][0], v1 = acc[ai][bj][m][1];
                     if (KIND == 0) { const f32x2 a = gelu_pk((f32x2){v0[0], v0[1]}), b = gelu_pk((f32x2){v0[2], v0[3]});
-                        v2u w; w.x = cvt_pk_bf16(a.x * silu_f(v1[0]), a.y * silu_f(v1[1])); w.y = cvt_pk_bf16(b.x * silu_f(v1[2]), b.y * silu_f(v1[3]));
-                        *(v2u*)(O1 + ro + bj * (HALF / 2)) = w; }
+                        wA[bj].x = cvt_pk_bf16(a.x * silu_f(v1[0]), a.y * silu_f(v1[1])); wA[bj].y = cvt_pk_bf16(b.x * silu_f(v1[2]), b.y * silu_f(v1[3])); }
                     else { float r[4], sb[4];
 #pragma unroll
                         for (int j = 0; j < 4; ++j) { const float ea = __builtin_amdgcn_exp2f(-1.4426950408889634f * v0[j]), eb = __builtin_amdgcn_exp2f(-1.4426950408889634f * v1[j]);
                             sb[j] = __builtin_amdgcn_rcpf(1.0f + eb); r[j] = (1.0f + eb) * __builtin_amdgcn_rcpf(1.0f + ea); }
-                        v2u w1, w2; w1.x = cvt_pk_bf16(r[0], r[1]); w1.y = cvt_pk_bf16(r[2], r[3]); w2.x = cvt_pk_bf16(sb[0], sb[1]); w2.y = cvt_pk_bf16(sb[2], sb[3]);
-                        *(v2u*)(O1 + ro + bj * (HALF / 2)) = w1; *(v2u*)(O2 + ro + bj * (HALF / 2)) = w2; } } }
+                        wA[bj].x = cvt_pk_bf16(r[0], r[1]); wA[bj].y = cvt_pk_bf16(r[2], r[3]); wB[bj].x = cvt_pk_bf16(sb[0], sb[1]); wB[bj].y = cvt_pk_bf16(sb[2], sb[3]); } }
+                RP_STORE(O1, wA);
+                if (KIND == 1) RP_STORE(O2, wB); }
+#undef RP_STORE
     }
     __device__ __forceinline__ void operator()(f32x4 (&acc)[2][2][4][2], const Unit& u, int wr, int wc, int fr, int fq) const {
         const int pn = u.pn, pm = u.pm + pmo, rloc = wr * 64 + fr, row0 = pm * BM + rloc;
@@ -326,27 +331,29 @@
     }
 };
 struct EpiFinal {
-    static constexpr bool PERM = false, TWOSEG = false;
+    static constexpr bool PERM = true, TWOSEG = false;
     float* Y; const bf16_t* P; bf16_t* slab; int pm_sub0; const bf16_t* XB;
     __device__ __forceinline__ void operator()(f32x4 (&acc)[2][2][4][2], const Unit& u, int wr, int wc, int fr, int fq) const {
-        if (u.kind == 1) { slab_store<false>(acc, u, wr, wc, fr, fq, slab, pm_sub0, nullptr); return; }
-        const int row0 = u.pm * BM + wr * 64 + fr, col0 = u.pn * BM + wc * 32 + 4 * fq;
+        if (u.kind == 1) { slab_store<true>(acc, u, wr, wc, fr, fq, slab, pm_sub0, nullptr); return; }
+        const int row0 = u.pm * BM + wr * 64 + fr, col0 = u.pn * BM + wc * 32 + 8 * fq;
 #define FN_OFF(it) ((size_t)(row0 + ((it) >> 2) * HALF + ((it) & 3) * 16) * DM + col0)
-        v2u xv[2][4], pv[2][4];
+        v4u xv[2][2], pv[2][2];
         { const size_t off = FN_OFF(0);
 #pragma unroll
-          for (int q = 0; q < 4; ++q) { const size_t o2 = off + (q >> 1) * HALF + (q & 1) * 16; xv[0][q] = *(const v2u*)(XB + o2); pv[0][q] = *(const v2u*)(P + o2); } }
+          for (int bj = 0; bj < 2; ++bj) { xv[0][bj] = *(const v4u*)(XB + off + bj * HALF); pv[0][bj] = *(const v4u*)(P + off + bj * HALF); } }
 #pragma unroll
         for (int it = 0; it < 8; ++it) { const int ai = it >> 2, m = it & 3, cb = it & 1, nb = cb ^ 1;
             if (it + 1 < 8) { const size_t off = FN_OFF(it + 1);
 #pragma unroll
-                for (int q = 0; q < 4; ++q) { const size_t o2 = off + (q >> 1) * HALF + (q & 1) * 16; xv[nb][q] = *(const v2u*)(XB + o2); pv[nb][q] = *(const v2u*)(P + o2); } }
+                for (int bj = 0; bj < 2; ++bj) { xv[nb][bj] = *(const v4u*)(XB + off + bj * HALF); pv[nb][bj] = *(const v4u*)(P + off + bj * HALF); } }
             asm volatile("" ::: "memory");
             const size_t off = FN_OFF(it);
 #pragma unroll
-            for (int q = 0; q < 4; ++q) { const int bj = q >> 1, n = q & 1; const size_t o2 = off + bj * HALF + n * 16; const v2u x1 = xv[cb][q], p = pv[cb][q]; const f32x4 a = acc[ai][bj][m][n];
-                f32x4 y; y[0] = bf_lo(x1.x) + sigmoid_f(a[0]) * bf_lo(p.x); y[1] = bf_hi(x1.x) + sigmoid_f(a[1]) * bf_hi(p.x); y[2] = bf_lo(x1.y) + sigmoid_f(a[2]) * bf_lo(p.y); y[3] = bf_hi(x1.y) + sigmoid_f(a[3]) * bf_hi(p.y);
-                *(f32x4*)(Y + o2) = y; }
+            for (int bj = 0; bj < 2; ++bj) { const v4u x1 = xv[cb][bj], p = pv[cb][bj]; const f32x4 a0 = acc[ai][bj][m][0], a1 = acc[ai][bj][m][1];
+                f32x4 y0, y1;
+                y0[0] = bf_lo(x1.x) + sigmoid_f(a0[0]) * bf_lo(p.x); y0[1] = bf_hi(x1.x) + sigmoid_f(a0[1]) * bf_hi(p.x); y0[2] = bf_lo(x1.y) + sigmoid_f(a0[2]) * bf_lo(p.y); y0[3] = bf_hi(x1.y) + sigmoid_f(a0[3]) * bf_hi(p.y);
+                y1[0] = bf_lo(x1.z) + sigmoid_f(a1[0]) * bf_lo(p.z); y1[1] = bf_hi(x1.z) + sigmoid_f(a1[1]) * bf_hi(p.z); y1[2] = bf_lo(x1.w) + sigmoid_f(a1[2]) * bf_lo(p.w); y1[3] = bf_hi(x1.w) + sigmoid_f(a1[3]) * bf_hi(p.w);
+                *(f32x4*)(Y + off + bj * HALF) = y0; *(f32x4*)(Y + off + bj * HALF + 4) = y1; }
             asm volatile("" ::: "memory"); }
 #undef FN_OFF
     }
@@ -356,7 +363,7 @@
 namespace att {
 constexpr float SCALE = 0.08838834764831845f, THR = 8.f;
 constexpr int SHM = 16384;
-constexpr int OFF_V = 0, OFF_K = 2 * SHM, OFF_TAB = 4 * SHM, OFF_WS = 4 * SHM + 2048, LDS_NEED = OFF_WS + 8 * 256;
+constexpr int OFF_V = 0, OFF_K = 4 * SHM, OFF_TAB = 6 * SHM, OFF_WS = 6 * SHM + 2048, LDS_NEED = OFF_WS + 8 * 256;
 #define KSWZ(row, colB) ((row) * 256 + ((colB) ^ (((row) & 7) << 4)))
 #define SBAR() __builtin_amdgcn_sched_barrier(0)
 __device__ __forceinline__ int v_st(int k, int c) { const int kk = (k & ~0xC) | ((k & 4) << 1) | ((k & 8) >> 1); return ((kk >> 3) * 4 + (c >> 5)) * 512 + ((kk & 7) * 32 + (c & 31)) * 2; }
@@ -406,109 +413,217 @@
 #pragma unroll
     for (int dd = 0; dd < 4; ++dd) kb[dd] = K_lds + KB * SHM + KSWZ(r32, (dd * 16 + hi * 8) * 2);
 #pragma unroll
-    for (int hf = 0; hf < 2; ++hf) {
-        bf16x8 f0[4], f1[4];
-#pragma unroll
-        for (int dd = 0; dd < 4; ++dd) { const char* a = kb[dd] + hf * 128; f0[dd] = *reinterpret_cast<const bf16x8*>(a); f1[dd] = *reinterpret_cast<const bf16x8*>(a + 32 * 256); }
+    for (int q4 = 0; q4 < 4; ++q4) {
+        bf16x8 f0[2], f1[2];
+#pragma unroll
+        for (int d2 = 0; d2 < 2; ++d2) { const int dd = (q4 & 1) * 2 + d2; const char* a = kb[dd] + (q4 >> 1) * 128; f0[d2] = *reinterpret_cast<const bf16x8*>(a); f1[d2] = *reinterpret_cast<const bf16x8*>(a + 32 * 256); }
         asm volatile("s_waitcnt lgkmcnt(0)" ::: "memory"); SBAR();
 #pragma unroll
-        for (int dd = 0; dd < 4; ++dd) { p0 = __builtin_amdgcn_mfma_f32_32x32x16_bf16(f0[dd], qr[hf * 4 + dd], p0, 0, 0, 0); p1 = __builtin_amdgcn_mfma_f32_32x32x16_bf16(f1[dd], qr[hf * 4 + dd], p1, 0, 0, 0); }
-    }
-}
+        for (int d2 = 0; d2 < 2; ++d2) { const int dd = (q4 & 1) * 2 + d2; p0 = __builtin_amdgcn_mfma_f32_32x32x16_bf16(f0[d2], qr[(q4 >> 1) * 4 + dd], p0, 0, 0, 0); p1 = __builtin_amdgcn_mfma_f32_32x32x16_bf16(f1[d2], qr[(q4 >> 1) * 4 + dd], p1, 0, 0, 0); }
+    }
+}
+typedef short s16x8 __attribute__((ext_vector_type(8)));
+__device__ __forceinline__ s16x4 trrd(int addr) { return __builtin_amdgcn_ds_read_tr16_b64_v4i16((LAS s16x4*)(unsigned long)(unsigned)addr); }
+__device__ __forceinline__ bf16x8 trcat(s16x4 l, s16x4 h) { return __builtin_bit_cast(bf16x8, (s16x8)__builtin_shufflevector(l, h, 0, 1, 2, 3, 4, 5, 6, 7)); }
 template <int VB>
 __device__ __forceinline__ void pv_tile(f32x16* o, int vb0, bf16x8 pa0, bf16x8 pa1, bf16x8 pa2, bf16x8 pa3) {
-#define TRRD(dst, off) asm volatile("ds_read_b64_tr_b16 %0, %1 offset:%2" : "=&v"(dst) : "v"(vb0), "i"(off) : "memory")
-#define PV_KS(ks, PA) do { s16x4 l0, l1, l2, l3, h0, h1, h2, h3; constexpr int b_ = VB * SHM + v_rd_off(0, ks, 0); \
-        TRRD(l0, b_); TRRD(h0, b_ + 2048); TRRD(l1, b_ + 512); TRRD(h1, b_ + 512 + 2048); TRRD(l2, b_ + 1024); TRRD(h2, b_ + 1024 + 2048); TRRD(l3, b_ + 1536); TRRD(h3, b_ + 1536 + 2048); \
-        asm volatile("s_waitcnt lgkmcnt(0)" ::: "memory"); SBAR();   \
-        o[0] = __builtin_amdgcn_mfma_f32_32x32x16_bf16(PA, (bf16x8){l0[0], l0[1], l0[2], l0[3], h0[0], h0[1], h0[2], h0[3]}, o[0], 0, 0, 0);   \
-        o[1] = __builtin_amdgcn_mfma_f32_32x32x16_bf16(PA, (bf16x8){l1[0], l1[1], l1[2], l1[3], h1[0], h1[1], h1[2], h1[3]}, o[1], 0, 0, 0);   \
-        o[2] = __builtin_amdgcn_mfma_f32_32x32x16_bf16(PA, (bf16x8){l2[0], l2[1], l2[2], l2[3], h2[0], h2[1], h2[2], h2[3]}, o[2], 0, 0, 0);   \
-        o[3] = __builtin_amdgcn_mfma_f32_32x32x16_bf16(PA, (bf16x8){l3[0], l3[1], l3[2], l3[3], h3[0], h3[1], h3[2], h3[3]}, o[3], 0, 0, 0); } while (0)
+#define PV_KS(ks, PA) do { constexpr int b_ = VB * SHM + v_rd_off(0, ks, 0); \
+        const s16x4 l0 = trrd(vb0 + b_), h0 = trrd(vb0 + b_ + 2048), l1 = trrd(vb0 + b_ + 512), h1 = trrd(vb0 + b_ + 512 + 2048), l2 = trrd(vb0 + b_ + 1024), h2 = trrd(vb0 + b_ + 1024 + 2048), l3 = trrd(vb0 + b_ + 1536), h3 = trrd(vb0 + b_ + 1536 + 2048); \
+        SBAR();   \
+        o[0] = __builtin_amdgcn_mfma_f32_32x32x16_bf16(PA, trcat(l0, h0), o[0], 0, 0, 0);   \
+        o[1] = __builtin_amdgcn_mfma_f32_32x32x16_bf16(PA, trcat(l1, h1), o[1], 0, 0, 0);   \
+        o[2] = __builtin_amdgcn_mfma_f32_32x32x16_bf16(PA, trcat(l2, h2), o[2], 0, 0, 0);   \
+        o[3] = __builtin_amdgcn_mfma_f32_32x32x16_bf16(PA, trcat(l3, h3), o[3], 0, 0, 0); } while (0)
     PV_KS(0, pa0); PV_KS(1, pa1); PV_KS(2, pa2); PV_KS(3, pa3);
 #undef PV_KS
-#undef TRRD
-}
-
-__device__ __forceinline__ void prompt_units(char* lds, const bf16* Q, const bf16* Kt, const bf16* Vt, const bf16* SZB, bf16* YB, const float* rel, int it0, int stride, int nit) {
+}
+
+__device__ __forceinline__ void step_uni(const bool act, f32x16* o, f32x16& p0, f32x16& p1, int vb, float& m_reg, float& l_reg, float& alpha, bf16x8& pa0, bf16x8& pa1, bf16x8& pa2, bf16x8& pa3) {
+    s16x4 l0, l1, h0, h1;
+#define PV_RD(ks) do { constexpr int b_ = v_rd_off(0, ks, 0); SBAR(); l0 = trrd(vb + b_); h0 = trrd(vb + b_ + 2048); l1 = trrd(vb + b_ + 512); h1 = trrd(vb + b_ + 512 + 2048); SBAR(); } while (0)
+#define PV_RD2(ks) do { constexpr int b_ = v_rd_off(0, ks, 0); SBAR(); l0 = trrd(vb + b_ + 1024); h0 = trrd(vb + b_ + 1024 + 2048); l1 = trrd(vb + b_ + 1536); h1 = trrd(vb + b_ + 1536 + 2048); SBAR(); } while (0)
+#define PV_M(i, PA, L, H) do { SBAR(); o[i] = __builtin_amdgcn_mfma_f32_32x32x16_bf16(PA, trcat(L, H), o[i], 0, 0, 0); SBAR(); } while (0)
+    constexpr float C2 = 1.4426950408889634f * SCALE;
+    float pmax = 0.f, mnL = 0.f, ps = 0.f;
+    PV_RD(0);
+    if (act) { pmax = p0[0];
+#pragma unroll
+        for (int r = 1; r < 16; ++r) pmax = fmaxf(pmax, p0[r]); }
+    PV_M(0, pa0, l0, h0);
+    if (act) {
+#pragma unroll
+        for (int r = 0; r < 8; ++r) pmax = fmaxf(pmax, p1[r]); }
+    PV_M(1, pa0, l1, h1);
+    PV_RD2(0);
+    if (act) {
+#pragma unroll
+        for (int r = 8; r < 16; ++r) pmax = fmaxf(pmax, p1[r]);
+        auto rr = __builtin_amdgcn_permlane32_swap(__float_as_uint(pmax), __float_as_uint(pmax), false, false);
+        pmax = fmaxf(__uint_as_float(rr[0]), __uint_as_float(rr[1])); }
+    PV_M(2, pa0, l0, h0);
+    if (act) { float mn;
+        if (__builtin_expect(__all((pmax - m_reg) * SCALE <= THR), 1)) { mn = m_reg; alpha = 1.f; }
+        else { mn = fmaxf(m_reg, pmax); alpha = __builtin_amdgcn_exp2f((m_reg - mn) * C2); m_reg = mn; }
+        mnL = -mn * C2; }
+    PV_M(3, pa0, l1, h1);
+    PV_RD(1);
+    if (act) {
+#pragma unroll
+        for (int r = 0; r < 16; ++r) p0[r] = fmaf(p0[r], C2, mnL); }
+    PV_M(0, pa1, l0, h0);
+    if (act) {
+#pragma unroll
+        for (int r = 0; r < 16; ++r) p1[r] = fmaf(p1[r], C2, mnL); }
+    PV_M(1, pa1, l1, h1);
+    PV_RD2(1);
+    if (act) {
+#pragma unroll
+        for (int r = 0; r < 4; ++r) p0[r] = __builtin_amdgcn_exp2f(p0[r]); }
+    PV_M(2, pa1, l0, h0);
+    if (act) {
+#pragma unroll
+        for (int r = 4; r < 8; ++r) p0[r] = __builtin_amdgcn_exp2f(p0[r]); }
+    PV_M(3, pa1, l1, h1);
+    PV_RD(2);
+    if (act) {
+#pragma unroll
+        for (int r = 8; r < 12; ++r) p0[r] = __builtin_amdgcn_exp2f(p0[r]); }
+    PV_M(0, pa2, l0, h0);
+    if (act) {
+#pragma unroll
+        for (int r = 12; r < 16; ++r) p0[r] = __builtin_amdgcn_exp2f(p0[r]); }
+    PV_M(1, pa2, l1, h1);
+    PV_RD2(2);
+    if (act) {
+#pragma unroll
+        for (int r = 0; r < 4; ++r) p1[r] = __builtin_amdgcn_exp2f(p1[r]); }
+    PV_M(2, pa2, l0, h0);
+    if (act) {
+#pragma unroll
+        for (int r = 4; r < 8; ++r) p1[r] = __builtin_amdgcn_exp2f(p1[r]); }
+    PV_M(3, pa2, l1, h1);
+    PV_RD(3);
+    if (act) {
+#pragma unroll
+        for (int r = 8; r < 12; ++r) p1[r] = __builtin_amdgcn_exp2f(p1[r]); }
+    PV_M(0, pa3, l0, h0);
+    if (act) {
+#pragma unroll
+        for (int r = 12; r < 16; ++r) p1[r] = __builtin_amdgcn_exp2f(p1[r]); }
+    PV_M(1, pa3, l1, h1);
+    PV_RD2(3);
+    if (act) {
+#pragma unroll
+        for (int r = 0; r < 16; ++r) ps += p0[r]; }
+    PV_M(2, pa3, l0, h0);
+    if (act) {
+#pragma unroll
+        for (int r = 0; r < 16; ++r) ps += p1[r];
+        auto rr = __builtin_amdgcn_permlane32_swap(__float_as_uint(ps), __float_as_uint(ps), false, false);
+        ps = __uint_as_float(rr[0]) + __uint_as_float(rr[1]);
+        l_reg = l_reg * alpha + ps; }
+    PV_M(3, pa3, l1, h1);
+#define PK4(P, B_, OUT) do { unsigned a0 = cvt_pk_bf16(P[B_+0], P[B_+1]), a1 = cvt_pk_bf16(P[B_+2], P[B_+3]);                          \
+        unsigned b0 = cvt_pk_bf16(P[B_+4], P[B_+5]), b1 = cvt_pk_bf16(P[B_+6], P[B_+7]);                                             \
+        auto r0 = __builtin_amdgcn_permlane32_swap(a0, b0, false, false); auto r1 = __builtin_amdgcn_permlane32_swap(a1, b1, false, false); \
+        v4u w = {r0[0], r1[0], r0[1], r1[1]}; OUT = *reinterpret_cast<bf16x8*>(&w); } while (0)
+    if (act) { PK4(p0, 0, pa0); PK4(p0, 8, pa1); PK4(p1, 0, pa2); PK4(p1, 8, pa3); }
+#undef PK4
+#undef PV_M
+#undef PV_RD
+#undef PV_RD2
+}
+
+__device__ __forceinline__ void prompt_units(char* lds, LAS unsigned char* ldsl, const bf16* Q, const bf16* Kt, const bf16* Vt, const bf16* SZB, bf16* YB, const float* rel, int it0, int stride, int nit) {
     const int tid = threadIdx.x, wid = __builtin_amdgcn_readfirstlane(tid >> 6), lane = tid & 63, r32 = lane & 31, hi = lane >> 5;
     char* V_lds = lds + OFF_V; char* K_lds = lds + OFF_K; float* tab = (float*)(lds + OFF_TAB);
     float* wsx = (float*)(lds + OFF_WS) + wid * 64; float* li_l = wsx, * al_l = wsx + 32;
-    const int sr = tid >> 4, sc = (tid & 15) * 8, vst0 = v_st(sr, sc), vst1 = v_st(32 + sr, sc), kws = KSWZ(sr, sc * 2);
+    const unsigned voffK0 = (unsigned)(8 * wid + (lane >> 4)) * (DBR * 2) + (unsigned)(((lane & 15) ^ (lane >> 4)) * 16);
+    const unsigned voffK1 = (unsigned)(8 * wid + 4 + (lane >> 4)) * (DBR * 2) + (unsigned)(((lane & 15) ^ (4 + (lane >> 4))) * 16);
+    const int kkv = 8 * wid + ((lane & 31) >> 2), kv = (kkv & ~0xC) | ((kkv & 4) << 1) | ((kkv & 8) >> 1);
+    const unsigned voffV = (unsigned)kv * (DBR * 2) + (unsigned)((lane >> 5) * 64 + (lane & 3) * 16);
     const int vb0 = (int)(uintptr_t)V_lds + v_rd_base(lane);
     const int qo = 32 * (wid & 1) + r32;
     if (it0 >= nit) return;
-    bf16x8 qr[8], st_k0, st_k1, st_v0, st_v1;
+    bf16x8 qr[8];
 #define JLO(qb_) ((4 * (qb_) - 8) > 0 ? (4 * (qb_) - 8) : 0)
 #define QLOAD(b_, h_, qb_) do { const bf16* qp_ = Q + (size_t)((b_) * SEQ + (qb_) * 256 + wid * 32 + r32) * DBR + (h_) * HD; \
         _Pragma("unroll") for (int d0 = 0; d0 < 8; ++d0) qr[d0] = *reinterpret_cast<const bf16x8*>(qp_ + d0 * 16 + hi * 8); } while (0)
-#define SLOAD(Kp, Vp, k0) do { st_v0 = *reinterpret_cast<const bf16x8*>((Vp) + (size_t)((k0) + sr) * DBR); st_v1 = *reinterpret_cast<const bf16x8*>((Vp) + (size_t)((k0) + 32 + sr) * DBR); \
-                               st_k0 = *reinterpret_cast<const bf16x8*>((Kp) + (size_t)((k0) + sr) * DBR); st_k1 = *reinterpret_cast<const bf16x8*>((Kp) + (size_t)((k0) + 32 + sr) * DBR); } while (0)
-#define SWRITE(bf) do { *(bf16x8*)(V_lds + (bf) * SHM + vst0) = st_v0; *(bf16x8*)(V_lds + (bf) * SHM + vst1) = st_v1; \
-                        *(bf16x8*)(K_lds + (bf) * SHM + kws) = st_k0; *(bf16x8*)(K_lds + (bf) * SHM + kws + 32 * 256) = st_k1; } while (0)
+#define DMA16(gp, lp) __builtin_amdgcn_global_load_lds((const unsigned*)(gp), (LAS unsigned*)(lp), 16, 0, 0)
+#define DMA_K(Kp, k0, bf) do { const char* g_ = (const char*)((Kp) + (size_t)(k0) * DBR); LAS unsigned char* l_ = ldsl + OFF_K + (bf) * SHM + wid * 2048; \
+        DMA16(g_ + voffK0, l_); DMA16(g_ + voffK1, l_ + 1024); } while (0)
+#define DMA_V(Vp, k0, bf) do { const char* g_ = (const char*)((Vp) + (size_t)(k0) * DBR); LAS unsigned char* l_ = ldsl + OFF_V + (bf) * SHM + wid * 2048; \
+        DMA16(g_ + voffV, l_); DMA16(g_ + 128 + voffV, l_ + 1024); } while (0)
+#define VM_WAIT(n) asm volatile("s_waitcnt vmcnt(" #n ")" ::: "memory")
     int it = it0, hprev = -1;
     { const int qb = it >> 7, bh = it & 127, b = bh >> 4, h = bh & 15;
-      QLOAD(b, h, qb); SLOAD(Kt + (size_t)(b * SEQ) * DBR + h * HD + sc, Vt + (size_t)(b * SEQ) * DBR + h * HD + sc, JLO(qb) * 64);
       if (tid < NREL) tab[tid] = rel[h * NREL + tid] * (1.0f / SCALE); hprev = h;
-      SWRITE(0); __syncthreads(); }
+      QLOAD(b, h, qb); DMA_K(Kt + (size_t)(b * SEQ) * DBR + h * HD, JLO(qb) * 64, 0);
+      { const v4u z = {0u, 0u, 0u, 0u}; *(v4u*)(V_lds + 3 * SHM + tid * 32) = z; *(v4u*)(V_lds + 3 * SHM + tid * 32 + 16) = z; }
+      VM_WAIT(0); __syncthreads(); }
     for (;;) {
         const int qb = it >> 7, bh = it & 127, b = bh >> 4, h = bh & 15;
         const int rowbase = b * SEQ + qb * 256;
         const int j_lo = JLO(qb), NT = 4 * qb + 4 - j_lo;
         const int cw = 4 * qb + (wid >> 1);
-        const bf16* Kh = Kt + (size_t)(b * SEQ) * DBR + h * HD + sc; const bf16* Vh = Vt + (size_t)(b * SEQ) * DBR + h * HD + sc;
+        const bf16* Kh = Kt + (size_t)(b * SEQ) * DBR + h * HD; const bf16* Vh = Vt + (size_t)(b * SEQ) * DBR + h * HD;
         float m_reg = -1e30f, l_reg = 0.f; f32x16 o[4] = {};
         const float tab256 = tab[256];
+        bool pend = false; int tl = 0; bf16x8 pa0 = {}, pa1 = {}, pa2 = {}, pa3 = {};
 #define STEP(t, BUF) do { \
-        if ((t) + 1 < NT) SLOAD(Kh, Vh, (j_lo + (t) + 1) * 64); \
+        DMA_V(Vh, (j_lo + (t)) * 64, (t) & 3); \
+        if ((t) + 1 < NT) DMA_K(Kh, (j_lo + (t) + 1) * 64, (BUF) ^ 1); \
         const int cd = cw - (j_lo + (t)); \
         if (cd >= 0 && cd <= 8) { \
             f32x16 p0, p1; \
             if (cd >= 3) { _Pragma("unroll") for (int r = 0; r < 16; ++r) { p0[r] = tab256; p1[r] = tab256; } } \
             else { const int dq = 64 * cd + qo - 4 * hi + 128; \
                 _Pragma("unroll") for (int r = 0; r < 16; ++r) { const int c = (r & 3) + 8 * (r >> 2); int i0 = dq - c, i1 = dq - c - 32; i0 = i0 > 256 ? 256 : i0; i1 = i1 > 256 ? 256 : i1; p0[r] = tab[i0]; p1[r] = tab[i1]; } } \
-            SBAR(); qkt<BUF>(p0, p1, K_lds, r32, hi, qr); \
-            float mn, al; partialSM(p0, p1, m_reg, mn, al); \
+            SBAR(); qkt<0>(p0, p1, K_lds + (BUF) * SHM, r32, hi, qr); \
+            float al = 1.f; \
+            step_uni(true, o, p0, p1, vb0 + (((t) - 1) & 3) * SHM, m_reg, l_reg, al, pa0, pa1, pa2, pa3);     \
             if (__any(al < 1.f)) { if (hi == 0) al_l[r32] = al; LDS_WAIT(); \
                 _Pragma("unroll") for (int d_ = 0; d_ < 4; ++d_) _Pragma("unroll") for (int r = 0; r < 16; ++r) o[d_][r] *= al_l[crow(r, hi)]; } \
-            bf16x8 pa0, pa1, pa2, pa3; finishSM(p0, p1, al, l_reg, pa0, pa1, pa2, pa3); SBAR(); \
-            pv_tile<BUF>(o, vb0, pa0, pa1, pa2, pa3); \
+            pend = true; tl = (t); \
         } \
-        if ((t) + 1 < NT) SWRITE((BUF) ^ 1); \
+        VM_WAIT(0); \
         __syncthreads(); } while (0)
-        for (int t = 0; t < NT; t += 2) { STEP(t, 0); STEP(t + 1, 1); }
+        _Pragma("unroll 1") for (int t = 0; t < NT; ++t) { const int buf = t & 1; STEP(t, buf); }
 #undef STEP
+        if (pend) pv_tile<0>(o, vb0 + (tl & 3) * SHM, pa0, pa1, pa2, pa3);
         const int itn = it + stride; const bool more = itn < nit;
         if (more) { const int qbn = itn >> 7, bhn = itn & 127, bn = bhn >> 4, hn = bhn & 15;
-            QLOAD(bn, hn, qbn); SLOAD(Kt + (size_t)(bn * SEQ) * DBR + hn * HD + sc, Vt + (size_t)(bn * SEQ) * DBR + hn * HD + sc, JLO(qbn) * 64); }
+            DMA_K(Kt + (size_t)(bn * SEQ) * DBR + hn * HD, JLO(qbn) * 64, 0); QLOAD(bn, hn, qbn); }
         if (hi == 0) li_l[r32] = l_reg; LDS_WAIT();
         float rli[16];
 #pragma unroll
         for (int r = 0; r < 16; ++r) rli[r] = __builtin_amdgcn_rcpf(li_l[crow(r, hi)]);
-        const int odd = r32 & 1;
+        int rb_e = rowbase, h_e = h, r32_e = r32, hi_e = hi; asm volatile("" : "+s"(rb_e), "+s"(h_e), "+v"(r32_e), "+v"(hi_e));
+        const int odd = r32_e & 1;
         unsigned zp[16][2];
 #pragma unroll
-        for (int r = 0; r < 16; ++r) { const size_t go = (size_t)(rowbase + wid * 32 + crow(r, hi)) * DBR + h * HD + (r32 - odd) + odd * 32;
+        for (int r = 0; r < 16; ++r) { const size_t go = (size_t)(rb_e + wid * 32 + crow(r, hi_e)) * DBR + h_e * HD + (r32_e - odd) + odd * 32;
 #pragma unroll
             for (int p = 0; p < 2; ++p) zp[r][p] = *(const unsigned*)(SZB + go + p * 64); }
 #pragma unroll
-        for (int r = 0; r < 16; ++r) { const size_t go = (size_t)(rowbase + wid * 32 + crow(r, hi)) * DBR + h * HD + (r32 - odd) + odd * 32;
+        for (int r = 0; r < 16; ++r) { const size_t go = (size_t)(rb_e + wid * 32 + crow(r, hi_e)) * DBR + h_e * HD + (r32_e - odd) + odd * 32;
 #pragma unroll
             for (int p = 0; p < 2; ++p) { const float va = o[2 * p][r] * rli[r], vb = o[2 * p + 1][r] * rli[r];
-                const float keep = odd ? vb : va, recv = __shfl_xor(odd ? va : vb, 1);
+                const float keep = odd ? vb : va, recv = __int_as_float(__builtin_amdgcn_mov_dpp(__float_as_int(odd ? va : vb), 0xB1, 0xF, 0xF, true));
                 const float lo = odd ? recv : keep, hi_ = odd ? keep : recv;
                 *(unsigned*)(YB + go + p * 64) = cvt_pk_bf16(lo * bf_lo(zp[r][p]), hi_ * bf_hi(zp[r][p])); } }
-        __syncthreads();
-        if (!more) break;
+        if (!more) { __syncthreads(); break; }
         { const int hn = (itn & 127) & 15; if (hn != hprev) { if (tid < NREL) tab[tid] = rel[hn * NREL + tid] * (1.0f / SCALE); hprev = hn; } }
-        SWRITE(0);
+        VM_WAIT(32);
         __syncthreads();
         it = itn;
     }
 #undef JLO
 #undef QLOAD
-#undef SLOAD
-#undef SWRITE
+#undef DMA16
+#undef DMA_K
+#undef DMA_V
+#undef VM_WAIT
 }
 
 constexpr int S_OFF_P = 0, S_OFF_ML = 8 * 80 * 16 * 4, S_OFF_OW = S_OFF_ML + 8 * 32 * 4 + 0, S_LDS_NEED = S_OFF_OW + 8 * 16 * 128 * 4;
@@ -626,6 +741,56 @@
             const float y2 = bf_lo(u2.y) * (acc[ib][4 * rq + 2] + bsi), y3 = bf_hi(u2.y) * (acc[ib][4 * rq + 3] + bsi);
             v2u w2; w2.x = cvt_pk_bf16(y0, y1); w2.y = cvt_pk_bf16(y2, y3); *(v2u*)(YA + go) = w2; } }
     __syncthreads();
+}
+__device__ __forceinline__ void prompt_stream(LAS unsigned char* lds, const bf16* VN, const bf16* UZ, bf16* YA, const bf16* Wm, const float* bs, int it0, int stride, int nit) {
+    if (it0 >= nit) return;
+    const int tid = threadIdx.x, wid = __builtin_amdgcn_readfirstlane(tid >> 6), lane = tid & 63, r32 = lane & 31, hi = lane >> 5;
+    v4u va[4], vb[4];
+#define SG_VLOAD(it_) do { const int b_ = (it_) >> 7, n_ = ((it_) >> 3) & 15, g_ = (it_) & 7; const size_t ro_ = (size_t)(b_ * SEQ + n_ * GCH + 2 * lane) * DBR + g_ * GDIM + wid * 32; \
+        _Pragma("unroll") for (int i_ = 0; i_ < 4; ++i_) { va[i_] = *(const v4u*)(VN + ro_ + i_ * 8); vb[i_] = *(const v4u*)(VN + ro_ + DBR + i_ * 8); } } while (0)
+#define SG_VWRITE() do { _Pragma("unroll") for (int i_ = 0; i_ < 4; ++i_) { const v4u a = va[i_], bb = vb[i_]; LAS unsigned char* dst = lds + OFF_VNT + ((wid * 4 + i_) * 8) * PITCH + lane * 4; \
+        *(LAS unsigned*)(dst + 0 * PITCH) = (a.x & 0xffffu) | (bb.x << 16); *(LAS unsigned*)(dst + 1 * PITCH) = (a.x >> 16) | (bb.x & 0xffff0000u); \
+        *(LAS unsigned*)(dst + 2 * PITCH) = (a.y & 0xffffu) | (bb.y << 16); *(LAS unsigned*)(dst + 3 * PITCH) = (a.y >> 16) | (bb.y & 0xffff0000u); \
+        *(LAS unsigned*)(dst + 4 * PITCH) = (a.z & 0xffffu) | (bb.z << 16); *(LAS unsigned*)(dst + 5 * PITCH) = (a.z >> 16) | (bb.z & 0xffff0000u); \
+        *(LAS unsigned*)(dst + 6 * PITCH) = (a.w & 0xffffu) | (bb.w << 16); *(LAS unsigned*)(dst + 7 * PITCH) = (a.w >> 16) | (bb.w & 0xffff0000u); } } while (0)
+#define SG_WLOAD(g_) do { _Pragma("unroll") for (int i_ = 0; i_ < 4; ++i_) { const int p = tid + i_ * 512, r = p >> 4, cpc = p & 15; \
+        *(LAS v4u*)(lds + OFF_W + r * PITCH + cpc * 16) = *(const v4u*)(Wm + (size_t)(g_) * GCH * GCH + r * GCH + cpc * 8); } } while (0)
+    int it = it0, gprev = it0 & 7;
+    SG_VLOAD(it); SG_WLOAD(gprev); SG_VWRITE();
+    __syncthreads();
+    for (;;) {
+        const int b = it >> 7, n = (it >> 3) & 15, g = it & 7, row0 = b * SEQ + n * GCH, c0 = g * GDIM;
+        v2u uu[4][4]; float bsv[4];
+#pragma unroll
+        for (int ib = 0; ib < 4; ++ib) { const int i = ib * 32 + r32; bsv[ib] = bs[g * GCH + i]; const size_t ro = (size_t)(row0 + i) * DBR + c0 + wid * 32 + 4 * hi;
+#pragma unroll
+            for (int rq = 0; rq < 4; ++rq) uu[ib][rq] = *(const v2u*)(UZ + ro + 8 * rq); }
+        const int itn = it + stride; const bool more = itn < nit;
+        if (more) SG_VLOAD(itn);
+        f32x16 acc[4] = {};
+#pragma unroll
+        for (int ks = 0; ks < 8; ++ks) {
+            const bf16x8 a = *(const LAS bf16x8*)(lds + OFF_VNT + (wid * 32 + r32) * PITCH + (ks * 16 + hi * 8) * 2);
+#pragma unroll
+            for (int ib = 0; ib < 4; ++ib) { if (ib < 2 && ks >= 4) continue;
+                const bf16x8 w = *(const LAS bf16x8*)(lds + OFF_W + (ib * 32 + r32) * PITCH + (ks * 16 + hi * 8) * 2);
+                acc[ib] = __builtin_amdgcn_mfma_f32_32x32x16_bf16(a, w, acc[ib], 0, 0, 0); } }
+        __syncthreads();
+        if (more) { const int gn = itn & 7; if (gn != gprev) { SG_WLOAD(gn); gprev = gn; } SG_VWRITE(); }
+#pragma unroll
+        for (int ib = 0; ib < 4; ++ib) { const int i = ib * 32 + r32; const float bsi = bsv[ib]; const size_t ro = (size_t)(row0 + i) * DBR + c0 + wid * 32 + 4 * hi;
+#pragma unroll
+            for (int rq = 0; rq < 4; ++rq) { const size_t go = ro + 8 * rq; const v2u u2 = uu[ib][rq];
+                const float y0 = bf_lo(u2.x) * (acc[ib][4 * rq + 0] + bsi), y1 = bf_hi(u2.x) * (acc[ib][4 * rq + 1] + bsi);
+                const float y2 = bf_lo(u2.y) * (acc[ib][4 * rq + 2] + bsi), y3 = bf_hi(u2.y) * (acc[ib][4 * rq + 3] + bsi);
+                v2u w2; w2.x = cvt_pk_bf16(y0, y1); w2.y = cvt_pk_bf16(y2, y3); *(v2u*)(YA + go) = w2; } }
+        __syncthreads();
+        if (!more) break;
+        it = itn;
+    }
+#undef SG_VLOAD
+#undef SG_VWRITE
+#undef SG_WLOAD
 }
 __device__ __forceinline__ void sample_unit(const bf16* VN, const bf16* UZ, bf16* YA, const float* w_s, const float* bs, int b, int iq) {
     const int tid = threadIdx.x, c = tid * 4, g = c >> 8; const int row0 = MP + b * DECT;
@@ -825,7 +990,7 @@
         for (int part = 0; part < 2; ++part) {
             const bool split = (G == 256);
             pg8::Order S; S.init(PB, WPP_T, PB, WPP_T, PLE, PLE, M, DM, PLE, 1, (split && !part) ? 80 : G, (split && !part) ? bx - 176 : bx, 0, 0, 0);
-            if (split) S.set_range(part ? 800 : 0, part ? 1056 : 800); else if (part) S.set_range(0, 0);
+            if (split) S.set_range(part ? 960 : 0, part ? 1056 : 960); else if (part) S.set_range(0, 0);
             pg8::EpiStore E{PBUF, DM, nullptr, 0};
             pg8::gemm_phase<pg8::EpiStore>(lds + RING_OFF, S, E);
         }
@@ -835,33 +1000,39 @@
         f32x4 lg[4][2], lb[4][2];
 #pragma unroll
         for (int j = 0; j < 4; ++j) { const int c = (lane + 64 * j) * 8; lg[j][0] = *(const f32x4*)(ln_g + c); lg[j][1] = *(const f32x4*)(ln_g + c + 4); lb[j][0] = *(const f32x4*)(ln_b + c); lb[j][1] = *(const f32x4*)(ln_b + c + 4); }
-        for (int m = gw; m < M; m += NGW) {
-            v4u* rp = (v4u*)(GV + (size_t)m * DBR) + lane;
-            float v[32]; float s = 0.f;
-#pragma unroll
-            for (int j = 0; j < 4; ++j) { const v4u w = rp[64 * j]; v[8 * j + 0] = bf_lo(w.x); v[8 * j + 1] = bf_hi(w.x); v[8 * j + 2] = bf_lo(w.y); v[8 * j + 3] = bf_hi(w.y);
-                v[8 * j + 4] = bf_lo(w.z); v[8 * j + 5] = bf_hi(w.z); v[8 * j + 6] = bf_lo(w.w); v[8 * j + 7] = bf_hi(w.w); }
-#pragma unroll
-            for (int j = 0; j < 32; ++j) s += v[j];
-            const float mean = wave_sum(s) * (1.f / DBR); float s2 = 0.f;
-#pragma unroll
-            for (int j = 0; j < 32; ++j) { v[j] -= mean; s2 += v[j] * v[j]; }
-            const float rstd = 1.0f / sqrtf(wave_sum(s2) * (1.f / DBR) + EPS);
-            float* fo = nullptr;
-            if (m >= MP) fo = out + OFF_GS + (size_t)(m - MP) * DBR; else if ((m & (SEQ - 1)) >= SEQ - GCH) fo = out + OFF_GP + (size_t)((m >> 11) * GCH + (m & (SEQ - 1)) - (SEQ - GCH)) * DBR;
-#pragma unroll
-            for (int j = 0; j < 4; ++j) { const int c = (lane + 64 * j) * 8; const f32x4 g0 = lg[j][0], g1 = lg[j][1], b0 = lb[j][0], b1 = lb[j][1];
-                f32x4 y0, y1; y0[0] = v[8 * j + 0] * rstd * g0[0] + b0[0]; y0[1] = v[8 * j + 1] * rstd * g0[1] + b0[1]; y0[2] = v[8 * j + 2] * rstd * g0[2] + b0[2]; y0[3] = v[8 * j + 3] * rstd * g0[3] + b0[3];
-                y1[0] = v[8 * j + 4] * rstd * g1[0] + b1[0]; y1[1] = v[8 * j + 5] * rstd * g1[1] + b1[1]; y1[2] = v[8 * j + 6] * rstd * g1[2] + b1[2]; y1[3] = v[8 * j + 7] * rstd * g1[3] + b1[3];
-                if (fo) { *(f32x4*)(fo + c) = y0; *(f32x4*)(fo + c + 4) = y1; }
-                v4u w; w.x = cvt_pk_bf16(y0[0], y0[1]); w.y = cvt_pk_bf16(y0[2], y0[3]); w.z = cvt_pk_bf16(y1[0], y1[1]); w.w = cvt_pk_bf16(y1[2], y1[3]); rp[64 * j] = w; }
-        }
+#define LN_LOAD(W_, m_) do { const v4u* rp_ = (const v4u*)(GV + (size_t)(m_) * DBR) + lane; _Pragma("unroll") for (int j = 0; j < 4; ++j) W_[j] = rp_[64 * j]; } while (0)
+#define LN_PROC(W_, m_) do { const int mm = (m_); v4u* rp = (v4u*)(GV + (size_t)mm * DBR) + lane;     \
+            float v[32]; float s = 0.f; \
+            _Pragma("unroll") for (int j = 0; j < 4; ++j) { const v4u w = W_[j]; v[8 * j + 0] = bf_lo(w.x); v[8 * j + 1] = bf_hi(w.x); v[8 * j + 2] = bf_lo(w.y); v[8 * j + 3] = bf_hi(w.y); \
+                v[8 * j + 4] = bf_lo(w.z); v[8 * j + 5] = bf_hi(w.z); v[8 * j + 6] = bf_lo(w.w); v[8 * j + 7] = bf_hi(w.w); } \
+            _Pragma("unroll") for (int j = 0; j < 32; ++j) s += v[j]; \
+            const float mean = wave_sum(s) * (1.f / DBR); float s2 = 0.f; \
+            _Pragma("unroll") for (int j = 0; j < 32; ++j) { v[j] -= mean; s2 += v[j] * v[j]; } \
+            const float rstd = 1.0f / sqrtf(wave_sum(s2) * (1.f / DBR) + EPS); \
+            float* fo = nullptr; \
+            if (mm >= MP) fo = out + OFF_GS + (size_t)(mm - MP) * DBR; else if ((mm & (SEQ - 1)) >= SEQ - GCH) fo = out + OFF_GP + (size_t)((mm >> 11) * GCH + (mm & (SEQ - 1)) - (SEQ - GCH)) * DBR; \
+            _Pragma("unroll") for (int j = 0; j < 4; ++j) { const int c = (lane + 64 * j) * 8; const f32x4 g0 = lg[j][0], g1 = lg[j][1], b0 = lb[j][0], b1 = lb[j][1]; \
+                f32x4 y0, y1; y0[0] = v[8 * j + 0] * rstd * g0[0] + b0[0]; y0[1] = v[8 * j + 1] * rstd * g0[1] + b0[1]; y0[2] = v[8 * j + 2] * rstd * g0[2] + b0[2]; y0[3] = v[8 * j + 3] * rstd * g0[3] + b0[3]; \
+                y1[0] = v[8 * j + 4] * rstd * g1[0] + b1[0]; y1[1] = v[8 * j + 5] * rstd * g1[1] + b1[1]; y1[2] = v[8 * j + 6] * rstd * g1[2] + b1[2]; y1[3] = v[8 * j + 7] * rstd * g1[3] + b1[3]; \
+                if (fo) { *(f32x4*)(fo + c) = y0; *(f32x4*)(fo + c + 4) = y1; } \
+                v4u w; w.x = cvt_pk_bf16(y0[0], y0[1]); w.y = cvt_pk_bf16(y0[2], y0[3]); w.z = cvt_pk_bf16(y1[0], y1[1]); w.w = cvt_pk_bf16(y1[2], y1[3]); rp[64 * j] = w; } } while (0)
+        { v4u wa[4], wb[4];
+          if (gw < M) LN_LOAD(wa, gw);
+          for (int m = gw; m < M; m += 2 * NGW) {
+              if (m + NGW < M) LN_LOAD(wb, m + NGW);
+              asm volatile("" ::: "memory");
+              LN_PROC(wa, m);
+              if (m + NGW < M) { if (m + 2 * NGW < M) LN_LOAD(wa, m + 2 * NGW);
+                  asm volatile("" ::: "memory");
+                  LN_PROC(wb, m + NGW); } } }
+#undef LN_LOAD
+#undef LN_PROC
         if (BOTH(2)) GRID_BAR();
     }
     if (IN(3)) {
-        att::prompt_units((char*)lds_raw, QB, KB, VB, SZB, YB, rel_bias, bx, G, NB * NH * 8);
+        att::prompt_units((char*)lds_raw, lds, QB, KB, VB, SZB, YB, rel_bias, bx, G, NB * NH * 8);
         for (int it = bx; it < DECB * NH; it += G) att::sample_unit((char*)lds_raw, QB, KB, VB, SZB, YB, cache_k, cache_v, rel_bias, it >> 4, it & 15);
-        for (int it = bx; it < NB * 16 * NGRP; it += G) sgu::prompt_unit(lds, GV, GU, YA, WSM, b_s, it >> 7, (it >> 3) & 15, it & 7);
+        sgu::prompt_stream(lds, GV, GU, YA, WSM, b_s, bx, G, NB * 16 * NGRP);
         for (int it = bx; it < DECB * 4; it += (G == 256 ? 128 : G)) { if (G == 256 && bx >= 128) break; sgu::sample_unit(GV, GU, YA, w_s, b_s, it >> 2, it & 3); }
         if (BOTH(3)) GRID_BAR();
     }
@@ -925,7 +1096,7 @@
     if (IN(7)) {
         pg8::Order S; S.init(X1B, WPG_T, X1B, WPG_T, DM, DM, MP, DM, DM, 1, G, bx, MS, 8, MP / 256); S.sub_first = bx & 1;
         pg8::EpiFinal E{out + OFF_Y, PBUF, SLAB, MP / 256, X1B};
-        pg8::gemm_phase<pg8::EpiFinal>(lds + RING_OFF, S, E);
+        pg8::gemm_phase<pg8::EpiFinal, false>(lds + RING_OFF, S, E);
         GRID_BAR();
         for (int i = vcu * 512 + tid; i < MS * DM / 4; i += G * 512) { f32x4 a = {0.f, 0.f, 0.f, 0.f};
 #pragma unroll
```
